# Kernel tuning notes

Measured on AMD Instinct MI355X. Metric: run time of the kernel, lower is better.

## Reference

```python
"""One inference step (prompt group + sample group) of a 2-layer hybrid decoder trunk.

Each layer: x += W_out( concat[ DilatedSWA(h), RGLRU(h) ] ) with h = RMSNorm(x) and one
combined input projection whose columns are split into q|k|v (attention head group,
8 heads x 64) and x_rnn|gate (RG-LRU channel group, 512 wide, 8 diagonal blocks);
then x += SwiGLU(RMSNorm(x)). Final RMSNorm.

Inputs:
  x_prompt   (BATCH, SEQ, D_MODEL)        positions 0..SEQ-1
  x_sample   (DEC_BATCH, DEC_SEQ, D_MODEL) positions PAST_LEN..PAST_LEN+DEC_SEQ-1
  cache_k    (DEPTH, DEC_BATCH, W_BUF, N_ATT_HEADS, HEAD_DIM)  rotated keys of the last
             W_BUF = min(MAX_WINDOW, PAST_LEN) positions (oldest first)
  cache_v    (DEPTH, DEC_BATCH, W_BUF, N_ATT_HEADS, HEAD_DIM)
  state_conv (DEPTH, DEC_BATCH, CONV_WIDTH-1, D_RNN)  last conv input rows
  state_h    (DEPTH, DEC_BATCH, D_RNN)                RG-LRU hidden state
  then weights (stacked over DEPTH).
Output tuple:
  y_prompt      (BATCH, SEQ, D_MODEL)
  y_sample      (DEC_BATCH, DEC_SEQ, D_MODEL)
  prompt_k      (DEPTH, BATCH, min(MAX_WINDOW, SEQ), N_ATT_HEADS, HEAD_DIM)
  prompt_v      (DEPTH, BATCH, min(MAX_WINDOW, SEQ), N_ATT_HEADS, HEAD_DIM)
  prompt_conv   (DEPTH, BATCH, CONV_WIDTH-1, D_RNN)
  prompt_h      (DEPTH, BATCH, D_RNN)
  sample_k      (DEPTH, DEC_BATCH, W_BUF, N_ATT_HEADS, HEAD_DIM)  updated window buffer
  sample_v      (DEPTH, DEC_BATCH, W_BUF, N_ATT_HEADS, HEAD_DIM)
  sample_conv   (DEPTH, DEC_BATCH, CONV_WIDTH-1, D_RNN)
  sample_h      (DEPTH, DEC_BATCH, D_RNN)
"""
import math
import jax, jax.numpy as jnp
from jax import lax

D_MODEL = 1024
BATCH = 1
SEQ = 16384
DEPTH = 2
DEC_BATCH = 32
DEC_SEQ = 4
PAST_LEN = 16384

HEAD_DIM = 64
D_ATT = D_MODEL // 2
N_ATT_HEADS = D_ATT // HEAD_DIM
D_RNN = D_MODEL - D_ATT
N_RNN_BLOCKS = 8
RNN_BLOCK = D_RNN // N_RNN_BLOCKS
CONV_WIDTH = 4
LRU_C = 8.0
DILATED_PATTERNS = ((128, 1), (512, 4), (2048, 16))
MAX_WINDOW = max(w for w, _ in DILATED_PATTERNS)
BAND = DILATED_PATTERNS[0][0] // DILATED_PATTERNS[0][1]
ROPE_THETA = 500000.0
ROT_DIM = HEAD_DIM // 4
D_FF = -(-8 * D_MODEL // (3 * 256)) * 256
D_IN = 3 * D_ATT + 2 * D_RNN
RMS_EPS = 1e-6


F32 = jnp.float32


def _rmsnorm(x, g):
    x32 = x.astype(F32)
    y = x32 * lax.rsqrt(jnp.mean(x32 * x32, axis=-1, keepdims=True) + RMS_EPS)
    return (y * g.astype(F32)).astype(x.dtype)


def _rope_partial(x, pos):
    half = ROT_DIM // 2
    inv = ROPE_THETA ** (-jnp.arange(half, dtype=F32) * 2.0 / ROT_DIM)
    ang = pos.astype(F32)[:, None] * inv[None, :]
    cos = jnp.cos(ang)[None, :, None, :]
    sin = jnp.sin(ang)[None, :, None, :]
    xr = x[..., :ROT_DIM].astype(F32)
    x1, x2 = xr[..., :half], xr[..., half:]
    rot = jnp.concatenate([x1 * cos - x2 * sin, x2 * cos + x1 * sin], axis=-1)
    return jnp.concatenate([rot.astype(x.dtype), x[..., ROT_DIM:]], axis=-1)


def _masked_softmax(s, valid):
    s = jnp.where(valid, s, -jnp.inf)
    m = jnp.max(s, axis=-1, keepdims=True)
    e = jnp.exp(s - m)
    den = jnp.sum(e, axis=-1, keepdims=True)
    return e / den, m[..., 0] + jnp.log(den[..., 0])


def _dilated_band_prompt(q, k, v, dil):
    B, S, H, E = q.shape
    span = dil * BAND
    Sp = -(-S // span) * span
    nb = Sp // span

    def blocks(t):
        t = jnp.pad(t, ((0, 0), (0, Sp - S), (0, 0), (0, 0)))
        return t.reshape(B, nb, BAND, dil, H, E)

    def with_prev(t):
        prev = jnp.pad(t, ((0, 0), (1, 0), (0, 0), (0, 0), (0, 0), (0, 0)))[:, :-1]
        return jnp.concatenate([prev, t], axis=2)

    qb = blocks(q)
    kk, vv = with_prev(blocks(k)), with_prev(blocks(v))
    s = jnp.einsum('bjarhe,bjcrhe->bjrhac', qb, kk) * (1.0 / math.sqrt(E))
    a = jnp.arange(BAND)[:, None]
    c = jnp.arange(2 * BAND)[None, :]
    dist = BAND + a - c
    band_ok = (dist >= 0) & (dist <= BAND)
    j = jnp.arange(nb)[:, None, None]
    valid = band_ok[None] & ((j > 0) | (c >= BAND)[None])
    p, lse = _masked_softmax(s, valid[None, :, None, None])
    o = jnp.einsum('bjrhac,bjcrhe->bjarhe', p, vv).reshape(B, Sp, H, E)[:, :S]
    lse = lse.transpose(0, 1, 4, 2, 3).reshape(B, Sp, H)[:, :S]
    return o, lse


def _dilated_gather_sample(q, kcat, vcat, dil, w_buf):
    B, T, H, E = q.shape
    i = jnp.arange(T)[:, None]
    mm = jnp.arange(BAND + 1)[None, :]
    idx = w_buf + i - dil * mm
    valid = idx >= 0
    idx = jnp.maximum(idx, 0)
    kg = kcat[:, idx]
    vg = vcat[:, idx]
    s = jnp.einsum('bthe,btmhe->bhtm', q, kg) * (1.0 / math.sqrt(E))
    p, lse = _masked_softmax(s, valid[None, None])
    o = jnp.einsum('bhtm,btmhe->bthe', p, vg)
    return o, lse.transpose(0, 2, 1)


def _merge_by_denominator(outs, lses):
    w = jax.nn.softmax(jnp.stack(lses, axis=0), axis=0)
    return jnp.sum(w[..., None] * jnp.stack(outs, axis=0), axis=0)


def _rglru(xc, h0, w_ga, b_ga, w_gx, b_gx, lam):
    B, T, _ = xc.shape
    x32 = xc.astype(F32)
    xb = x32.reshape(B, T, N_RNN_BLOCKS, RNN_BLOCK)
    r = jax.nn.sigmoid(jnp.einsum('btnc,ncd->btnd', xb, w_ga.astype(F32)).reshape(B, T, D_RNN) + b_ga.astype(F32))
    ig = jax.nn.sigmoid(jnp.einsum('btnc,ncd->btnd', xb, w_gx.astype(F32)).reshape(B, T, D_RNN) + b_gx.astype(F32))
    log_a = -LRU_C * r * jax.nn.softplus(-lam.astype(F32))
    a = jnp.exp(log_a)
    b = jnp.sqrt(-jnp.expm1(2.0 * log_a)) * (ig * x32)

    def step(h, ab):
        at, bt = ab
        h = at * h + bt
        return h, h

    h_last, hs = lax.scan(step, h0.astype(F32), (a.swapaxes(0, 1), b.swapaxes(0, 1)))
    return hs.swapaxes(0, 1), h_last


def _layer(x, pos, cache_k, cache_v, conv_state, h0,
           g1, w_in, conv_w, conv_b, w_ga, b_ga, w_gx, b_gx, lam, w_out,
           g2, w_fg, w_fu, w_fd, prompt):
    B, T, _ = x.shape
    hn = _rmsnorm(x, g1)
    z = hn @ w_in
    q, k, v, xr, yg = jnp.split(z, [D_ATT, 2 * D_ATT, 3 * D_ATT, 3 * D_ATT + D_RNN], axis=-1)
    q = _rope_partial(q.reshape(B, T, N_ATT_HEADS, HEAD_DIM), pos)
    k = _rope_partial(k.reshape(B, T, N_ATT_HEADS, HEAD_DIM), pos)
    v = v.reshape(B, T, N_ATT_HEADS, HEAD_DIM)
    q32 = q.astype(F32)
    if prompt:
        res = [_dilated_band_prompt(q32, k.astype(F32), v.astype(F32), d) for _, d in DILATED_PATTERNS]
        keep = min(MAX_WINDOW, T)
        new_k, new_v = k[:, T - keep:], v[:, T - keep:]
    else:
        w_buf = cache_k.shape[1]
        kcat = jnp.concatenate([cache_k, k], axis=1)
        vcat = jnp.concatenate([cache_v, v], axis=1)
        res = [_dilated_gather_sample(q32, kcat.astype(F32), vcat.astype(F32), d, w_buf) for _, d in DILATED_PATTERNS]
        new_k, new_v = kcat[:, T:], vcat[:, T:]
    att = _merge_by_denominator([o for o, _ in res], [l for _, l in res])
    att = att.astype(x.dtype).reshape(B, T, D_ATT)
    xpad = jnp.concatenate([conv_state, xr], axis=1)
    xc = sum(xpad[:, j:j + T] * conv_w[j] for j in range(CONV_WIDTH)) + conv_b
    new_conv = xpad[:, T:]
    hs, h_last = _rglru(xc, h0, w_ga, b_ga, w_gx, b_gx, lam)
    rnn = hs.astype(x.dtype) * jax.nn.gelu(yg, approximate=True)
    x = x + jnp.concatenate([att, rnn], axis=-1) @ w_out
    hf = _rmsnorm(x, g2)
    x = x + (jax.nn.silu(hf @ w_fg) * (hf @ w_fu)) @ w_fd
    return x, new_k, new_v, new_conv, h_last.astype(x.dtype)


def setup_inputs(seed: int = 0) -> dict:
    key = jax.random.key(seed)
    ks = jax.random.split(key, 24)
    w_buf = min(MAX_WINDOW, PAST_LEN)
    nrm = lambda k, shape, s: jax.random.normal(k, shape, F32) * s
    a0 = jax.random.uniform(ks[14], (DEPTH, D_RNN), F32, minval=0.9, maxval=0.999)
    sa = a0 ** (1.0 / LRU_C)
    return {
        "x_prompt": nrm(ks[0], (BATCH, SEQ, D_MODEL), 1.0),
        "x_sample": nrm(ks[1], (DEC_BATCH, DEC_SEQ, D_MODEL), 1.0),
        "cache_k": nrm(ks[2], (DEPTH, DEC_BATCH, w_buf, N_ATT_HEADS, HEAD_DIM), 1.0),
        "cache_v": nrm(ks[3], (DEPTH, DEC_BATCH, w_buf, N_ATT_HEADS, HEAD_DIM), 1.0),
        "state_conv": nrm(ks[4], (DEPTH, DEC_BATCH, CONV_WIDTH - 1, D_RNN), 1.0),
        "state_h": nrm(ks[5], (DEPTH, DEC_BATCH, D_RNN), 0.5),
        "norm1_g": 1.0 + nrm(ks[6], (DEPTH, D_MODEL), 0.01),
        "w_in": nrm(ks[7], (DEPTH, D_MODEL, D_IN), D_MODEL ** -0.5),
        "conv_w": nrm(ks[8], (DEPTH, CONV_WIDTH, D_RNN), CONV_WIDTH ** -0.5),
        "conv_b": nrm(ks[9], (DEPTH, D_RNN), 0.01),
        "w_gate_a": nrm(ks[10], (DEPTH, N_RNN_BLOCKS, RNN_BLOCK, RNN_BLOCK), RNN_BLOCK ** -0.5),
        "b_gate_a": nrm(ks[11], (DEPTH, D_RNN), 0.01),
        "w_gate_x": nrm(ks[12], (DEPTH, N_RNN_BLOCKS, RNN_BLOCK, RNN_BLOCK), RNN_BLOCK ** -0.5),
        "b_gate_x": nrm(ks[13], (DEPTH, D_RNN), 0.01),
        "lru_lambda": jnp.log(sa) - jnp.log1p(-sa),
        "w_out": nrm(ks[15], (DEPTH, D_MODEL, D_MODEL), D_MODEL ** -0.5),
        "norm2_g": 1.0 + nrm(ks[16], (DEPTH, D_MODEL), 0.01),
        "w_ffn_gate": nrm(ks[17], (DEPTH, D_MODEL, D_FF), D_MODEL ** -0.5),
        "w_ffn_up": nrm(ks[18], (DEPTH, D_MODEL, D_FF), D_MODEL ** -0.5),
        "w_ffn_down": nrm(ks[19], (DEPTH, D_FF, D_MODEL), D_FF ** -0.5),
        "final_norm_g": 1.0 + nrm(ks[20], (D_MODEL,), 0.01),
    }


def reference(x_prompt, x_sample, cache_k, cache_v, state_conv, state_h,
              norm1_g, w_in, conv_w, conv_b, w_gate_a, b_gate_a, w_gate_x, b_gate_x,
              lru_lambda, w_out, norm2_g, w_ffn_gate, w_ffn_up, w_ffn_down, final_norm_g):
    B, S, _ = x_prompt.shape
    T = x_sample.shape[1]
    pos_p = jnp.arange(S, dtype=jnp.int32)
    pos_s = PAST_LEN + jnp.arange(T, dtype=jnp.int32)
    xp, xs = x_prompt, x_sample
    pk, pv, pc, ph, sk, sv, sc, sh = [], [], [], [], [], [], [], []
    for l in range(DEPTH):
        w = (norm1_g[l], w_in[l], conv_w[l], conv_b[l], w_gate_a[l], b_gate_a[l],
             w_gate_x[l], b_gate_x[l], lru_lambda[l], w_out[l], norm2_g[l],
             w_ffn_gate[l], w_ffn_up[l], w_ffn_down[l])
        conv0 = jnp.zeros((B, CONV_WIDTH - 1, D_RNN), xp.dtype)
        h0 = jnp.zeros((B, D_RNN), xp.dtype)
        xp, k1, v1, c1, h1 = _layer(xp, pos_p, None, None, conv0, h0, *w, prompt=True)
        xs, k2, v2, c2, h2 = _layer(xs, pos_s, cache_k[l], cache_v[l], state_conv[l], state_h[l], *w, prompt=False)
        pk.append(k1); pv.append(v1); pc.append(c1); ph.append(h1)
        sk.append(k2); sv.append(v2); sc.append(c2); sh.append(h2)
    y_prompt = _rmsnorm(xp, final_norm_g)
    y_sample = _rmsnorm(xs, final_norm_g)
    return (y_prompt, y_sample,
            jnp.stack(pk), jnp.stack(pv), jnp.stack(pc), jnp.stack(ph),
            jnp.stack(sk), jnp.stack(sv), jnp.stack(sc), jnp.stack(sh))
```

## Files before the change

### kernel.hip

```cpp
#define MK_ONE_LAUNCH 1
#include <hip/hip_runtime.h>
#include <cstdio>
#include <cstdint>

namespace pg8 {
#define PG8_LAS __attribute__((address_space(3)))
typedef unsigned short bf16_t;
typedef short bf16x8 __attribute__((ext_vector_type(8)));
typedef float f32x4 __attribute__((ext_vector_type(4)));
typedef unsigned u32x4 __attribute__((ext_vector_type(4)));
constexpr int BM = 256, BK = 64, HALF = 128, HTB = HALF * BK * 2  , STAGE_BYTES = 8 * HTB, NXCD = 8, WGM = 8;

__host__ __device__ __forceinline__ int lds_byte(int r, int c) { const int st = (r >> 4) * 2 + (c >> 5), rr = r & 15, cc = c & 31, ob = rr * 64 + cc * 2; return st * 1024 + (ob ^ (((ob >> 9) & 1) << 5)); }
__host__ __device__ __forceinline__ void stage_rc(int b, int& R, int& C) { const int st = b / 1024, sb = b % 1024, swz = sb ^ (((sb >> 9) & 1) << 5); R = (st >> 1) * 16 + swz / 64; C = (st & 1) * 32 + (swz % 64) / 2; }
__host__ __device__ __forceinline__ int perm32(int rho) { const int n = rho >> 4, i = rho & 15; return 8 * (i >> 2) + 4 * n + (i & 3); }

struct Unit { int pm, pn; };
struct Gemm { const bf16_t* A; const bf16_t* Bt; int M, N, K; };

struct StaticOrder {
    int nM, nN, nwg, G, c;
    __host__ __device__ void init(int M, int N, int G_, int c_) { nM = M / BM; nN = N / BM; nwg = nM * nN; G = G_; c = c_; }
    __host__ __device__ bool next(int i, Unit& u) const {
        const long L = (long)i * G + c; if (L >= nwg) return false;
        int wgid = (int)L; { const int q = nwg / NXCD, r = nwg % NXCD, xcd = wgid % NXCD, off = wgid / NXCD; wgid = (xcd < r ? xcd * (q + 1) : r * (q + 1) + (xcd - r) * q) + off; }
        const int nig = WGM * nN, gid = wgid / nig, fm = gid * WGM, gsz = (nM - fm) < WGM ? (nM - fm) : WGM;
        u.pm = fm + ((wgid % nig) % gsz); u.pn = (wgid % nig) / gsz; return true;
    }
    __device__ __forceinline__ void a_ready(const Unit&) const {}
    __device__ __forceinline__ void done(const Unit&) const {}
};

__device__ __forceinline__ int opaque_tid() { int t = threadIdx.x; asm volatile("" : "+v"(t)); return t; }
__device__ __forceinline__ unsigned cvt_pk_bf16(float lo, float hi) { unsigned r; asm volatile("v_cvt_pk_bf16_f32 %0, %1, %2" : "=v"(r) : "v"(lo), "v"(hi)); return r; }

struct NoBg { struct Regs {}; __device__ __forceinline__ void begin(Regs&) const {} __device__ __forceinline__ void end(Regs&) const {} };
template <class Epi, class Sched, bool ALIGN_EPI = false, bool SP2 = false, class Bg = NoBg>
__device__ __forceinline__ void gemm_phase(PG8_LAS unsigned char* lds, const Gemm g, const Sched& S, const Epi& E, const Bg& B = Bg()) {
    const int tid = opaque_tid(), wid = __builtin_amdgcn_readfirstlane(tid >> 6), lane = tid & 63, wr = wid >> 2, wc = wid & 3, fr = lane & 15, fq = lane >> 4;
    const int K = g.K, nt = K / BK;
    unsigned voffA[2], voffB[2];
#pragma unroll
    for (int i = 0; i < 2; ++i) { int R, C; stage_rc(tid * 16 + i * 8192, R, C); const int Rb = Epi::PERM ? ((R & ~31) + perm32(R & 31)) : R;
        voffA[i] = (unsigned)(R * K + C) * 2u; voffB[i] = (unsigned)(Rb * K + C) * 2u; }
    const unsigned kstep = (unsigned)(BK * 2);
    const unsigned hstep = (unsigned)HALF * K * 2;
    const unsigned tstep = 2 * hstep;
    const __amdgpu_buffer_rsrc_t rsA = __builtin_amdgcn_make_buffer_rsrc((void*)g.A, 0, (int)((unsigned)g.M * (unsigned)K * 2u), 0x00020000);
    const __amdgpu_buffer_rsrc_t rsB = __builtin_amdgcn_make_buffer_rsrc((void*)g.Bt, 0, (int)((unsigned)g.N * (unsigned)K * 2u), 0x00020000);
    const unsigned ldsw = (unsigned)wid * 1024u;
    const int aoff = lds_byte(wr * 64 + fr, fq * 8), boff = lds_byte(wc * 32 + fr, fq * 8);
#define PG8_SA(b, h) (((b) * 2 + (h)) * HTB)
#define PG8_SB(b, h) ((4 + (b) * 2 + (h)) * HTB)
#define PG8_STAGE(bufoff, gbase, voff) do { _Pragma("unroll") for (int _i = 0; _i < 2; ++_i) \
        __builtin_amdgcn_raw_ptr_buffer_load_lds(PG8_RSRC_##voff, (PG8_LAS void*)(lds + (bufoff) + ldsw + _i * 8192), 16, (int)(voff)[_i], (int)(gbase), 0, 0); } while (0)
#define PG8_RSRC_voffA rsA
#define PG8_RSRC_voffB rsB
#define PG8_LDA(dst, b, h) do { _Pragma("unroll") for (int m = 0; m < 4; ++m) _Pragma("unroll") for (int k = 0; k < 2; ++k) dst[m][k] = *(const PG8_LAS bf16x8*)(lds + PG8_SA(b, h) + aoff + m * 2048 + k * 1024); } while (0)
#define PG8_LDB(dst, b, h) do { _Pragma("unroll") for (int n = 0; n < 2; ++n) _Pragma("unroll") for (int k = 0; k < 2; ++k) dst[n][k] = *(const PG8_LAS bf16x8*)(lds + PG8_SB(b, h) + boff + n * 2048 + k * 1024); } while (0)
#define PG8_MMA(ai, bj, At, Bt) do { __builtin_amdgcn_s_setprio(1); _Pragma("unroll") for (int m = 0; m < 4; ++m) _Pragma("unroll") for (int n = 0; n < 2; ++n) _Pragma("unroll") for (int k = 0; k < 2; ++k) \
        acc[ai][bj][m][n] = __builtin_amdgcn_mfma_f32_16x16x32_bf16(Bt[n][k], At[m][k], acc[ai][bj][m][n], 0, 0, 0); __builtin_amdgcn_s_setprio(0); } while (0)
#define PG8_WAIT_V(n) asm volatile("s_waitcnt vmcnt(" #n ")" ::: "memory")
#define PG8_WAIT_L(n) asm volatile("s_waitcnt lgkmcnt(" #n ")" ::: "memory")
#define PG8_BAR __builtin_amdgcn_s_barrier()
#define PG8_SCHED __builtin_amdgcn_sched_barrier(0)
    Unit cur, nxt; int ui = 0;
    if (!S.next(0, cur)) return;
    f32x4 acc[2][2][4][2];
#pragma unroll
    for (int a = 0; a < 2; ++a)
#pragma unroll
        for (int b = 0; b < 2; ++b)
#pragma unroll
            for (int m = 0; m < 4; ++m)
#pragma unroll
                for (int n = 0; n < 2; ++n) acc[a][b][m][n] = (f32x4){0.f, 0.f, 0.f, 0.f};
    bf16x8 At[4][2], B0[2][2], B1[2][2];
    unsigned cA = (unsigned)cur.pm * tstep, cB = (unsigned)cur.pn * tstep;
    S.a_ready(cur);
    if constexpr (SP2) {
        PG8_STAGE(PG8_SB(0, 0), cB, voffB); PG8_STAGE(PG8_SB(0, 1), cB + hstep, voffB); PG8_STAGE(PG8_SA(0, 0), cA, voffA); PG8_STAGE(PG8_SA(0, 1), cA + hstep, voffA);
        if (wr == 1) PG8_BAR;
        PG8_WAIT_V(2); PG8_BAR;
        PG8_STAGE(PG8_SB(1, 0), cB + kstep, voffB); PG8_STAGE(PG8_SA(1, 0), cA + kstep, voffA); PG8_STAGE(PG8_SB(1, 1), cB + hstep + kstep, voffB);
        PG8_WAIT_V(6); PG8_BAR;
    } else {
        PG8_STAGE(PG8_SB(0, 0), cB, voffB); PG8_STAGE(PG8_SA(0, 0), cA, voffA); PG8_STAGE(PG8_SB(0, 1), cB + hstep, voffB); PG8_STAGE(PG8_SA(0, 1), cA + hstep, voffA);
        if (wr == 1) PG8_BAR;
        PG8_WAIT_V(4); PG8_BAR;
        PG8_STAGE(PG8_SB(1, 0), cB + kstep, voffB); PG8_STAGE(PG8_SA(1, 0), cA + kstep, voffA); PG8_STAGE(PG8_SB(1, 1), cB + hstep + kstep, voffB);
        PG8_WAIT_V(6); PG8_BAR;
    }
    for (;;) {
        const bool has_next = S.next(ui + 1, nxt);
        const unsigned nA = has_next ? (unsigned)nxt.pm * tstep : cA, nB = has_next ? (unsigned)nxt.pn * tstep : cB;
        for (int t = 0; t < nt; t += 2) {
            const bool last = (t == nt - 2);
            const unsigned a1 = cA + (unsigned)(t + 1) * kstep;
            const unsigned a2 = last ? nA : cA + (unsigned)(t + 2) * kstep, b2 = last ? nB : cB + (unsigned)(t + 2) * kstep;
            const unsigned a3 = a2 + kstep, b3 = b2 + kstep;
            if (last && has_next) S.a_ready(nxt);
            if constexpr (SP2) {
            PG8_LDB(B0, 0, 0); PG8_LDB(B1, 0, 1); PG8_SCHED; PG8_LDA(At, 0, 0); PG8_STAGE(PG8_SA(1, 1), a1 + hstep, voffA);
            PG8_WAIT_V(8); PG8_WAIT_L(0); PG8_BAR; PG8_MMA(0, 0, At, B0); PG8_MMA(0, 1, At, B1); PG8_BAR; PG8_SCHED;
            PG8_LDA(At, 0, 1); PG8_STAGE(PG8_SB(0, 0), b2, voffB); PG8_STAGE(PG8_SB(0, 1), b2 + hstep, voffB); PG8_STAGE(PG8_SA(0, 0), a2, voffA);
            PG8_WAIT_V(8); PG8_WAIT_L(0); PG8_BAR; PG8_MMA(1, 0, At, B0); PG8_MMA(1, 1, At, B1); PG8_BAR; PG8_SCHED;
            PG8_LDB(B0, 1, 0); PG8_LDB(B1, 1, 1); PG8_SCHED; PG8_LDA(At, 1, 0); PG8_STAGE(PG8_SA(0, 1), a2 + hstep, voffA);
            PG8_WAIT_V(8); PG8_WAIT_L(0); PG8_BAR; PG8_MMA(0, 0, At, B0); PG8_MMA(0, 1, At, B1); PG8_BAR; PG8_SCHED;
            PG8_LDA(At, 1, 1); PG8_STAGE(PG8_SB(1, 0), b3, voffB); PG8_STAGE(PG8_SB(1, 1), b3 + hstep, voffB); PG8_STAGE(PG8_SA(1, 0), a3, voffA);
            PG8_WAIT_V(8); PG8_WAIT_L(0); PG8_BAR; PG8_MMA(1, 0, At, B0); PG8_MMA(1, 1, At, B1); PG8_BAR; PG8_SCHED;
            } else {
            PG8_LDB(B0, 0, 0); PG8_SCHED; PG8_LDA(At, 0, 0); PG8_STAGE(PG8_SA(1, 1), a1 + hstep, voffA);
            PG8_WAIT_L(8); PG8_BAR; PG8_WAIT_L(0); PG8_MMA(0, 0, At, B0); PG8_BAR; PG8_SCHED;
            PG8_LDB(B1, 0, 1); PG8_STAGE(PG8_SB(0, 0), b2, voffB);
            PG8_BAR; PG8_WAIT_L(0); PG8_MMA(0, 1, At, B1); PG8_BAR;
            PG8_LDA(At, 0, 1); PG8_STAGE(PG8_SA(0, 0), a2, voffA);
            PG8_BAR; PG8_WAIT_L(0); PG8_MMA(1, 0, At, B0); PG8_BAR; PG8_SCHED;
            PG8_STAGE(PG8_SB(0, 1), b2 + hstep, voffB);
            PG8_WAIT_V(6); PG8_BAR; PG8_MMA(1, 1, At, B1); PG8_BAR;
            PG8_LDB(B0, 1, 0); PG8_SCHED; PG8_LDA(At, 1, 0); PG8_STAGE(PG8_SA(0, 1), a2 + hstep, voffA);
            PG8_WAIT_L(8); PG8_BAR; PG8_WAIT_L(0); PG8_MMA(0, 0, At, B0); PG8_BAR; PG8_SCHED;
            PG8_LDB(B1, 1, 1); PG8_STAGE(PG8_SB(1, 0), b3, voffB);
            PG8_BAR; PG8_WAIT_L(0); PG8_MMA(0, 1, At, B1); PG8_BAR;
            PG8_LDA(At, 1, 1); PG8_STAGE(PG8_SA(1, 0), a3, voffA);
            PG8_BAR; PG8_WAIT_L(0); PG8_MMA(1, 0, At, B0); PG8_BAR; PG8_SCHED;
            PG8_STAGE(PG8_SB(1, 1), b3 + hstep, voffB);
            PG8_WAIT_V(6); PG8_BAR; PG8_MMA(1, 1, At, B1); PG8_BAR;
            }
        }
        if constexpr (ALIGN_EPI) { if (wr == 0) PG8_BAR; }
        if constexpr (!Epi::AFTER_DRAIN) { typename Bg::Regs bgr; E(acc, cur, wr, wc, fr, fq, ui, B, bgr); B.end(bgr); S.done(cur); }
        if (!has_next) break;
#pragma unroll
        for (int a = 0; a < 2; ++a)
#pragma unroll
            for (int b = 0; b < 2; ++b)
#pragma unroll
                for (int m = 0; m < 4; ++m)
#pragma unroll
                    for (int n = 0; n < 2; ++n) acc[a][b][m][n] = (f32x4){0.f, 0.f, 0.f, 0.f};
        cur = nxt; cA = nA; cB = nB; ++ui;
        if constexpr (ALIGN_EPI) { if (wr == 1) PG8_BAR; }
    }
    PG8_WAIT_V(0);
    if constexpr (!ALIGN_EPI) { if (wr == 0) PG8_BAR; }
    PG8_BAR;
#undef PG8_SA
#undef PG8_SB
#undef PG8_STAGE
#undef PG8_RSRC_voffA
#undef PG8_RSRC_voffB
#undef PG8_LDA
#undef PG8_LDB
#undef PG8_MMA
#undef PG8_WAIT_V
#undef PG8_WAIT_L
#undef PG8_BAR
#undef PG8_SCHED
}
}

#define LAS __attribute__((address_space(3)))
#define GAS __attribute__((address_space(1)))
typedef unsigned short bf16_t;
typedef short bf16x8 __attribute__((ext_vector_type(8)));
typedef short s16x4 __attribute__((ext_vector_type(4)));
typedef float f32x4 __attribute__((ext_vector_type(4)));
typedef float f32x16 __attribute__((ext_vector_type(16)));
typedef unsigned u32x4 __attribute__((ext_vector_type(4)));
typedef unsigned u32x2 __attribute__((ext_vector_type(2)));

constexpr int MP = 16384;
constexpr int MS = 128;
constexpr int MROWS = MP + MS;
constexpr int MTOT = 16640;
constexpr int DM = 1024, DIN = 2560, DA = 512, DR = 512, DFF = 2816, NGU = 2 * DFF;
constexpr int NH = 8, HD = 64, WBUF = 2048, NB = 32, NT = 4, NLAYER = 2;
constexpr int ROPE_ROWS = MP + NT;
constexpr float RMS_EPS = 1e-6f;
constexpr float QSCALE = 0.18033688011112042f;

constexpr size_t O_YP = 0, O_YS = 16777216, O_PK = 16908288, O_PV = 19005440, O_PC = 21102592, O_PH = 21105664,
                 O_SK = 21106688, O_SV = 88215552, O_SC = 155324416, O_SH = 155422720, O_END = 155455488;

constexpr size_t MiB = 1u << 20;
constexpr size_t WS_CTL = 0, CTL_ZERO_BYTES = 1 * MiB;
constexpr size_t WS_ROPE = 1 * MiB;
constexpr size_t WS_WGT = 3 * MiB;
constexpr size_t WS_SP = WS_WGT + 512 * 1024;
constexpr size_t WS_W = 5 * MiB, W_LAYER = 24 * MiB;
constexpr size_t W_IN = 0, W_OUT = 5242880, W_GU = 7340032, W_FD = 18874368;
constexpr size_t WS_SSQP = 53 * MiB, SSQP_STRIDE = 1114112;
constexpr size_t WS_QS = 59 * MiB;
constexpr size_t WS_XRS = WS_QS + 512 * 1024;
constexpr size_t WS_LSE = 60 * MiB;
constexpr size_t WS_XBA = 62 * MiB;
constexpr size_t WS_XBB = 95 * MiB;
constexpr size_t WS_X = 128 * MiB;
constexpr size_t WS_Q = 193 * MiB, WS_K = 210 * MiB, WS_V = 227 * MiB, WS_XR = 244 * MiB, WS_GY = 261 * MiB, WS_HL = 278 * MiB, WS_CA = 295 * MiB;
constexpr size_t WS_OG = 312 * MiB, OG_STRIDE = 16 * MiB;
constexpr size_t WS_MIX = 360 * MiB;
constexpr size_t WS_H = 393 * MiB;
constexpr size_t WS_AGGA = 483 * MiB, WS_AGGH = 484 * MiB, WS_CARRY = 485 * MiB;
constexpr size_t WS_ACC = 486 * MiB;
constexpr size_t WS_XP = 491 * MiB;
constexpr size_t WS_END = 556 * MiB;

constexpr int CW_BAR = 4096;
constexpr int CW_RG = 16384;

constexpr int LDS_BYTES = 155648;
constexpr int MISC_OFF = 150 * 1024;

struct Args { const float* in[21]; float* out; unsigned char* ws; int ph_lo, ph_hi; };
typedef const volatile __attribute__((address_space(4))) Args* KArgsPtr;
__device__ __forceinline__ KArgsPtr kargs() { return (KArgsPtr)__builtin_amdgcn_kernarg_segment_ptr(); }
#define LOAD_ARGS(a) Args a; { KArgsPtr k_ = kargs(); _Pragma("unroll") for (int i_ = 0; i_ < 21; ++i_) a.in[i_] = (const float*)k_->in[i_]; a.out = (float*)k_->out; a.ws = (unsigned char*)k_->ws; a.ph_lo = 0; a.ph_hi = 0; }
__device__ __forceinline__ bool phase_on(int k) { KArgsPtr k_ = kargs(); const int lo = k_->ph_lo, hi = k_->ph_hi; return lo <= k && k < hi; }

__device__ __forceinline__ unsigned f2bf(float f) { unsigned u = __builtin_bit_cast(unsigned, f); return (u + 0x7fffu + ((u >> 16) & 1u)) >> 16; }
__device__ __forceinline__ unsigned pk2(float lo, float hi) { return f2bf(lo) | (f2bf(hi) << 16); }
__device__ __forceinline__ float bf2f(unsigned short b) { return __builtin_bit_cast(float, (unsigned)b << 16); }
__device__ __forceinline__ unsigned cvtpk(float lo, float hi) { return pg8::cvt_pk_bf16(lo, hi); }
__device__ __forceinline__ float fexp2(float x) { return __builtin_amdgcn_exp2f(x); }
__device__ __forceinline__ float frcp(float x) { return __builtin_amdgcn_rcpf(x); }
__device__ __forceinline__ float sigmoidf_(float x) { return frcp(1.0f + fexp2(-1.4426950408889634f * x)); }
__device__ __forceinline__ float gelu_tanh(float x) {
    const float u = x * (1.0f + 0.044715f * x * x);
    return x * frcp(1.0f + fexp2(-2.3022081565f * u));
}
#define LDS_WAIT() asm volatile("s_waitcnt lgkmcnt(0)" ::: "memory")
#define VM_WAIT() asm volatile("s_waitcnt vmcnt(0)" ::: "memory")

using pg8::Unit;
__device__ __forceinline__ float row_rstd(const float* ssqp, int row) {
    const f32x4* p = (const f32x4*)(ssqp + (size_t)row * 16);
    const f32x4 a = p[0], b = p[1], c = p[2], d = p[3];
    const f32x4 s = (a + b) + (c + d);
    const float ss = (s[0] + s[1]) + (s[2] + s[3]);
    return 1.0f / sqrtf(ss * (1.0f / DM) + RMS_EPS);
}

constexpr int RSTD_OFF = 131072, RSTD_MAX_UNITS = 8;
template <class Sched>
__device__ __forceinline__ void fill_rstd_table(LAS unsigned char* lds, const float* ssqp  , const Sched& S) {
    const int tid = pg8::opaque_tid();
    Unit u;
    for (int i = 0; i < RSTD_MAX_UNITS && S.next(i, u); ++i) {
        const int row = u.pm * 256 + (tid >> 1);
        const f32x4* p = (const f32x4*)(ssqp + (size_t)row * 16) + (tid & 1) * 2;
        const f32x4 s = p[0] + p[1];
        float ss = (s[0] + s[1]) + (s[2] + s[3]);
        ss += __shfl_xor(ss, 1);
        if ((tid & 1) == 0) ((LAS float*)(lds + RSTD_OFF))[i * 256 + (tid >> 1)] = 1.0f / sqrtf(ss * (1.0f / DM) + RMS_EPS);
    }
    LDS_WAIT();
    __syncthreads();
}

struct PanelOrder {
    int j, R, nN;
    __device__ __forceinline__ bool next(int i, Unit& u) const { const int id = j + i * R; if (j < 0 || id >= nN) return false; u.pm = 0; u.pn = id; return true; }
    __device__ __forceinline__ void a_ready(const Unit&) const {}
    __device__ __forceinline__ void done(const Unit&) const {}
};

struct EpiG1 {
    static constexpr bool PERM = true, AFTER_DRAIN = false;
    LAS unsigned char* lds; unsigned char* ws; float* out; int l; int row0; bool samp;
    template <class Bg> __device__ __forceinline__ void operator()(const f32x4 (&acc)[2][2][4][2], const Unit& u, int wr, int wc, int fr, int fq, int ui, const Bg& B, typename Bg::Regs& bgr) const {
        const int sect = u.pn >> 1;
        const LAS float* rtab = (const LAS float*)(lds + RSTD_OFF) + ui * 256;
        const bool dorope = (sect <= 1) && ((wc & 1) == 0);
        const bool rl = dorope && (fq < 2);
        const int cbase = (u.pn & 1) * 256 + wc * 32;
        const int ca0 = cbase + (rl ? 4 * fq : 8 * fq), ca1 = cbase + (rl ? 8 + 4 * fq : 8 * fq + 4);
        const float* rope = (const float*)(ws + WS_ROPE) + 4 * (fq & 1);
        bf16_t* bdst = (bf16_t*)(ws + (sect == 0 ? WS_Q : sect == 1 ? WS_K : sect == 2 ? WS_V : sect == 3 ? WS_XR : WS_GY));
        float* pdst = out + (sect == 1 ? O_PK + (size_t)l * WBUF * 512 : sect == 2 ? O_PV + (size_t)l * WBUF * 512 : O_PC + (size_t)l * 3 * 512);
        const int prow0 = (sect == 3) ? (MP - 3) : (MP - WBUF);
        const bool has_p = (sect >= 1 && sect <= 3);
        float* sdst = (sect == 0) ? (float*)(ws + WS_QS) : (sect == 3) ? (float*)(ws + WS_XRS) : out + (sect == 1 ? O_SK : O_SV) + (size_t)l * NB * WBUF * 512;
        const float qs_ = (sect == 0) ? QSCALE : 1.0f;
#pragma unroll
        for (int ai = 0; ai < 2; ++ai) {
            if (ai == 1) { asm volatile("" ::: "memory"); B.begin(bgr); }
            if (samp && ai == 1) continue;
#pragma unroll
            for (int m = 0; m < 4; ++m) {
                const int rloc = ai * 128 + wr * 64 + m * 16 + fr, row = row0 + u.pm * 256 + rloc;
                const float rs = rtab[rloc];
                f32x4 cs = {1.f, 1.f, 1.f, 1.f}, sn = {0.f, 0.f, 0.f, 0.f};
                if (dorope) {
                    const int pos = samp ? (MP + (row & 3)) : row;
                    const float* rp = rope + (size_t)pos * 16;
                    cs = *(const f32x4*)rp; sn = *(const f32x4*)(rp + 8);
                }
#pragma unroll
                for (int bj = 0; bj < 2; ++bj) {
                    f32x4 v0 = acc[ai][bj][m][0] * rs, v1 = acc[ai][bj][m][1] * rs;
                    if (rl) { const f32x4 x1 = v0, x2 = v1; v0 = x1 * cs - x2 * sn; v1 = x2 * cs + x1 * sn; }
                    if (sect == 4) {
#pragma unroll
                        for (int e = 0; e < 4; ++e) { v0[e] = gelu_tanh(v0[e]); v1[e] = gelu_tanh(v1[e]); }
                    }
                    if (!samp || sect == 4) {
                        u32x2 w0, w1; w0.x = cvtpk(v0[0] * qs_, v0[1] * qs_); w0.y = cvtpk(v0[2] * qs_, v0[3] * qs_); w1.x = cvtpk(v1[0] * qs_, v1[1] * qs_); w1.y = cvtpk(v1[2] * qs_, v1[3] * qs_);
                        bf16_t* bp = bdst + (size_t)row * 512 + 128 * bj;
                        if (dorope) { *(u32x2*)(bp + ca0) = w0; *(u32x2*)(bp + ca1) = w1; }
                        else { *(u32x4*)(bp + ca0) = (u32x4){w0.x, w0.y, w1.x, w1.y}; }
                        if (has_p && row >= prow0) { float* o = pdst + (size_t)(row - prow0) * 512 + 128 * bj; *(f32x4*)(o + ca0) = v0; *(f32x4*)(o + ca1) = v1; }
                    } else {
                        const int s = row - MP;
                        const size_t srow = (sect == 1 || sect == 2) ? ((size_t)(s >> 2) * WBUF + (WBUF - NT) + (s & 3)) : (size_t)s;
                        float* o = sdst + srow * 512 + 128 * bj; *(f32x4*)(o + ca0) = v0; *(f32x4*)(o + ca1) = v1;
                    }
                }
                if (m & 1) asm volatile("" ::: "memory");
            }
        }
    }
};

struct EpiRes {
    static constexpr bool PERM = true, AFTER_DRAIN = false;
    const float* xin_p; const float* xin_s;
    const bf16_t* XBin; bf16_t* XBout; float* ssqp_out; int row0; bool samp;
    template <class Bg> __device__ __forceinline__ void operator()(const f32x4 (&acc)[2][2][4][2], const Unit& u, int wr, int wc, int fr, int fq, int ui, const Bg& B, typename Bg::Regs& bgr) const {
        const int cb = u.pn * 256 + wc * 32 + 8 * fq;
#pragma unroll
        for (int ai = 0; ai < 2; ++ai) {
            if (ai == 1) { asm volatile("" ::: "memory"); B.begin(bgr); }
            if (samp && ai == 1) continue;
#pragma unroll
            for (int m = 0; m < 4; ++m) {
                const int row = row0 + u.pm * 256 + ai * 128 + wr * 64 + m * 16 + fr;
                float ss = 0.f;
#pragma unroll
                for (int bj = 0; bj < 2; ++bj) {
                    const int c0 = cb + 128 * bj;
                    f32x4 a0, a1;
                    if (xin_p) { const float* xr_ = samp ? (xin_s + (size_t)(row - MP) * DM) : (xin_p + (size_t)row * DM); a0 = *(const f32x4*)(xr_ + c0); a1 = *(const f32x4*)(xr_ + c0 + 4); }
                    else { const u32x4 xw = *(const u32x4*)(XBin + (size_t)row * DM + c0);
                        a0 = (f32x4){__builtin_bit_cast(float, xw.x << 16), __builtin_bit_cast(float, xw.x & 0xffff0000u), __builtin_bit_cast(float, xw.y << 16), __builtin_bit_cast(float, xw.y & 0xffff0000u)};
                        a1 = (f32x4){__builtin_bit_cast(float, xw.z << 16), __builtin_bit_cast(float, xw.z & 0xffff0000u), __builtin_bit_cast(float, xw.w << 16), __builtin_bit_cast(float, xw.w & 0xffff0000u)}; }
                    const f32x4 v0 = acc[ai][bj][m][0] + a0, v1 = acc[ai][bj][m][1] + a1;
                    u32x4 w; w.x = cvtpk(v0[0], v0[1]); w.y = cvtpk(v0[2], v0[3]); w.z = cvtpk(v1[0], v1[1]); w.w = cvtpk(v1[2], v1[3]);
                    *(u32x4*)(XBout + (size_t)row * DM + c0) = w;
                    ss += (v0[0] * v0[0] + v0[1] * v0[1]) + (v0[2] * v0[2] + v0[3] * v0[3]) + (v1[0] * v1[0] + v1[1] * v1[1]) + (v1[2] * v1[2] + v1[3] * v1[3]);
                }
                ss += __shfl_xor(ss, 16); ss += __shfl_xor(ss, 32);
                if (fq == 0) ssqp_out[(size_t)row * 16 + u.pn * 4 + wc] = ss;
                if (m & 1) asm volatile("" ::: "memory");
            }
        }
    }
};

struct EpiG3 {
    static constexpr bool PERM = true, AFTER_DRAIN = false;
    LAS unsigned char* lds; bf16_t* H; int row0; bool samp;
    template <class Bg> __device__ __forceinline__ void operator()(const f32x4 (&acc)[2][2][4][2], const Unit& u, int wr, int wc, int fr, int fq, int ui, const Bg& B, typename Bg::Regs& bgr) const {
        const int c0 = u.pn * 128 + wc * 32 + 8 * fq;
        const LAS float* rtab = (const LAS float*)(lds + RSTD_OFF) + ui * 256;
#pragma unroll
        for (int ai = 0; ai < 2; ++ai) {
            if (ai == 1) { asm volatile("" ::: "memory"); B.begin(bgr); }
            if (samp && ai == 1) continue;
#pragma unroll
            for (int m = 0; m < 4; ++m) {
                const int row = row0 + u.pm * 256 + ai * 128 + wr * 64 + m * 16 + fr;
                const float rs = rtab[ai * 128 + wr * 64 + m * 16 + fr];
                float hv[8];
#pragma unroll
                for (int n = 0; n < 2; ++n)
#pragma unroll
                    for (int e = 0; e < 4; ++e) { const float g = acc[ai][0][m][n][e] * rs, up = acc[ai][1][m][n][e] * rs; hv[4 * n + e] = g * up * sigmoidf_(g); }
                u32x4 w; w.x = cvtpk(hv[0], hv[1]); w.y = cvtpk(hv[2], hv[3]); w.z = cvtpk(hv[4], hv[5]); w.w = cvtpk(hv[6], hv[7]);
                *(u32x4*)(H + (size_t)row * DFF + c0) = w;
                asm volatile("" ::: "memory");
            }
        }
    }
};

#define XB_TMO      128
#define XB_XCNT(j)  (256  + 64 * (j))
#define XB_XSUB(j)  (1280 + 64 * (j))
#define XB_XGEN(j)  (2304 + 64 * (j))
#define XB_TOP      3328
#define XB_TOPGEN   3392
#define XCD_BAR_WORDS 3456
#define XB_SPIN_CAP (1u << 18)
__device__ __forceinline__ unsigned xb_ld(unsigned* p)              { return __hip_atomic_load(p, __ATOMIC_RELAXED, __HIP_MEMORY_SCOPE_AGENT); }
__device__ __forceinline__ unsigned xb_add(unsigned* p, unsigned v) { return __hip_atomic_fetch_add(p, v, __ATOMIC_RELAXED, __HIP_MEMORY_SCOPE_AGENT); }
__device__ __forceinline__ unsigned xb_xcc_id() { return (unsigned)__builtin_amdgcn_s_getreg((3 << 11) | 20) & 0xFu; }
#define XB_SPIN(cond, bar) do { unsigned _sp = 0; while (cond) { __builtin_amdgcn_s_sleep(1); \
    if ((++_sp & 255u) == 0u) { if (xb_ld(&(bar)[XB_TMO])) break; if (_sp > XB_SPIN_CAP) { atomicAdd(&(bar)[XB_TMO], 1u); break; } } } } while (0)
struct XcdBarrier { unsigned* bar; unsigned x; volatile LAS unsigned* st; };
__device__ __forceinline__ XcdBarrier xcd_barrier_post(unsigned* bar, volatile LAS unsigned* st) {
    XcdBarrier b; b.bar = bar; b.x = xb_xcc_id(); b.st = st;
    if (threadIdx.x == 0) (void)xb_add(&bar[XB_XCNT(b.x)], 1u);
    return b;
}
__device__ __forceinline__ void xcd_barrier_complete(unsigned* bar, unsigned x, unsigned& nloc, unsigned& nx) {
    const unsigned G = gridDim.x * gridDim.y * gridDim.z;
    unsigned sum, cnt, mine, sp = 0u;
    for (;;) {
        sum = 0u; cnt = 0u; mine = 0u;
#pragma unroll
        for (unsigned j = 0; j < 16; ++j) { const unsigned c = xb_ld(&bar[XB_XCNT(j)]); sum += c; cnt += (c > 0u) ? 1u : 0u; mine = (j == x) ? c : mine; }
        if (sum == G) break;
        __builtin_amdgcn_s_sleep(1);
        if ((++sp & 255u) == 0u) { if (xb_ld(&bar[XB_TMO])) break; if (sp > XB_SPIN_CAP) { atomicAdd(&bar[XB_TMO], 1u); break; } }
    }
    nloc = mine > 0u ? mine : 1u; nx = cnt > 0u ? cnt : 1u;
}
__device__ __forceinline__ void xcd_barrier(const XcdBarrier& b) {
    asm volatile("s_waitcnt vmcnt(0)" ::: "memory");
    __syncthreads();
    if (threadIdx.x == 0) {
        unsigned* bar = b.bar;
        __builtin_amdgcn_s_waitcnt(0);
        unsigned nloc = b.st[0], nx = b.st[1];
        if (nloc == 0u) { xcd_barrier_complete(bar, b.x, nloc, nx); b.st[0] = nloc; b.st[1] = nx; }
        const unsigned old = xb_add(&bar[XB_XSUB(b.x)], 1u);
        const unsigned gen = old / nloc;
        if (old + 1u == (gen + 1u) * nloc) {
            __builtin_amdgcn_fence(__ATOMIC_RELEASE, "agent");
            asm volatile("s_waitcnt vmcnt(0)" ::: "memory");
            const unsigned og = xb_add(&bar[XB_TOP], 1u);
            const unsigned tg = og / nx;
            if (og + 1u == (tg + 1u) * nx) xb_add(&bar[XB_TOPGEN], 1u);
            else XB_SPIN(xb_ld(&bar[XB_TOPGEN]) == tg, bar);
            __builtin_amdgcn_fence(__ATOMIC_ACQUIRE, "agent");
            xb_add(&bar[XB_XGEN(b.x)], 1u);
            asm volatile("s_waitcnt vmcnt(0)" ::: "memory");
        } else {
            XB_SPIN(xb_ld(&bar[XB_XGEN(b.x)]) == gen, bar);
            __builtin_amdgcn_fence(__ATOMIC_ACQUIRE, "agent");
            asm volatile("s_waitcnt vmcnt(0)" ::: "memory");
        }
    }
    __syncthreads();
}

__device__ __forceinline__ float wave_sum(float v) {
#pragma unroll
    for (int o = 1; o < 64; o <<= 1) v += __shfl_xor(v, o);
    return v;
}
__device__ __forceinline__ float wave_max(float v) {
#pragma unroll
    for (int o = 1; o < 64; o <<= 1) v = fmaxf(v, __shfl_xor(v, o));
    return v;
}
__device__ __forceinline__ void transpose_item(const float* W, int K, int N, bf16_t* WT, int item, const float* g, int rowmode, LAS float* scr, int lane) {
    const int nblk = N / 32, kb = item / nblk, nb = item % nblk, k0 = 64 * kb, n0 = 32 * nb;
    {
        f32x4 v[8]; float gk[8];
#pragma unroll
        for (int i = 0; i < 8; ++i) { const int kk = (lane >> 3) + 8 * i; v[i] = *(const f32x4*)(W + (size_t)(k0 + kk) * N + n0 + 4 * (lane & 7)); gk[i] = g ? g[k0 + kk] : 1.0f; }
#pragma unroll
        for (int i = 0; i < 8; ++i) { const int kk = (lane >> 3) + 8 * i; LAS float* d = scr + kk * 33 + 4 * (lane & 7); d[0] = v[i][0] * gk[i]; d[1] = v[i][1] * gk[i]; d[2] = v[i][2] * gk[i]; d[3] = v[i][3] * gk[i]; }
    }
    LDS_WAIT(); asm volatile("" ::: "memory");
    const int c = lane & 7;
#pragma unroll
    for (int j = 0; j < 4; ++j) { const int n = (lane >> 3) + 8 * j; const LAS float* s = scr + (8 * c) * 33 + n;
        u32x4 o; o.x = pk2(s[0 * 33], s[1 * 33]); o.y = pk2(s[2 * 33], s[3 * 33]); o.z = pk2(s[4 * 33], s[5 * 33]); o.w = pk2(s[6 * 33], s[7 * 33]);
        const int nn = n0 + n; int row;
        if (rowmode == 0) row = nn;
        else if (rowmode == 3) { const int d = nn & 63; row = (nn < 1024 && d < 16) ? ((nn & ~15) + 8 * ((d >> 2) & 1) + 4 * (d >> 3) + (d & 3)) : nn; }
        else row = 256 * (nn >> 7) + (nn & 127) + (rowmode == 2 ? 128 : 0);
        *(u32x4*)(WT + (size_t)row * K + k0 + 8 * c) = o; }
    LDS_WAIT(); asm volatile("" ::: "memory");
}
__device__ __forceinline__ void xrow_to_bf16(const float* xrow, bf16_t* orow, float* ssq16, int lane) {
    f32x4 v[4]; float s = 0.f;
    if (xrow) {
        const f32x4* xr = (const f32x4*)xrow + lane;
#pragma unroll
        for (int j = 0; j < 4; ++j) { v[j] = xr[64 * j]; s += (v[j].x * v[j].x + v[j].y * v[j].y) + (v[j].z * v[j].z + v[j].w * v[j].w); }
    } else {
#pragma unroll
        for (int j = 0; j < 4; ++j) v[j] = (f32x4){0.f, 0.f, 0.f, 0.f};
    }
    s = wave_sum(s);
    unsigned long long* o8 = (unsigned long long*)orow + lane;
#pragma unroll
    for (int j = 0; j < 4; ++j) o8[64 * j] = (unsigned long long)pk2(v[j].x, v[j].y) | ((unsigned long long)pk2(v[j].z, v[j].w) << 32);
    if (lane < 16) ssq16[lane] = (lane == 0) ? s : 0.f;
}
__device__ __forceinline__ void sincos_d(double x, float& c, float& s) {
    const double k = __builtin_rint(x * 0.6366197723675814);
    double r = __builtin_fma(-k, 1.5707963267948966, x); r = __builtin_fma(-k, 6.123233995736766e-17, r);
    const int q = ((int)k) & 3;
    const double r2 = r * r;
    double sp = -7.6471637318198164759e-13; sp = sp * r2 + 1.6059043836821614599e-10; sp = sp * r2 - 2.5052108385441718775e-08; sp = sp * r2 + 2.7557319223985890653e-06;
    sp = sp * r2 - 1.9841269841269841270e-04; sp = sp * r2 + 8.3333333333333333333e-03; sp = sp * r2 - 1.6666666666666666667e-01; const double sn = r + r * r2 * sp;
    double cp = 4.7794773323873852974e-14; cp = cp * r2 - 1.1470745597729724714e-11; cp = cp * r2 + 2.0876756987868098979e-09; cp = cp * r2 - 2.7557319223985890653e-07;
    cp = cp * r2 + 2.4801587301587301587e-05; cp = cp * r2 - 1.3888888888888888889e-03; cp = cp * r2 + 4.1666666666666666667e-02; cp = cp * r2 - 0.5; const double cn = 1.0 + r2 * cp;
    const double sv = (q == 0) ? sn : (q == 1) ? cn : (q == 2) ? -sn : -cn;
    const double cv = (q == 0) ? cn : (q == 1) ? -sn : (q == 2) ? -cn : sn;
    c = (float)cv; s = (float)sv;
}

constexpr int WCV_I_IN = (DM / 64) * (DIN / 32), WCV_I_OUT = (DM / 64) * (DM / 32), WCV_I_F = (DM / 64) * (DFF / 32), WCV_I_D = (DFF / 64) * (DM / 32);
constexpr int WCV_I_LAYER = WCV_I_IN + WCV_I_OUT + 2 * WCV_I_F + WCV_I_D, WCV_TOTAL = NLAYER * WCV_I_LAYER, WCV_FIRST = WCV_I_LAYER;
__device__ __forceinline__ void weight_convert_items(const Args& a, LAS float* scr, int it0, int it1, int gw, int ngw, int lane) {
    unsigned char* ws = a.ws;
    for (int it = it0 + gw; it < it1; it += ngw) {
        const int l = it / WCV_I_LAYER; int r = it % WCV_I_LAYER;
        unsigned char* wl = ws + WS_W + (size_t)l * W_LAYER;
        if (r < WCV_I_IN) { transpose_item(a.in[7] + (size_t)l * DM * DIN, DM, DIN, (bf16_t*)(wl + W_IN), r, a.in[6] + l * DM, 3, scr, lane); continue; } r -= WCV_I_IN;
        if (r < WCV_I_OUT) { transpose_item(a.in[15] + (size_t)l * DM * DM, DM, DM, (bf16_t*)(wl + W_OUT), r, nullptr, 0, scr, lane); continue; } r -= WCV_I_OUT;
        if (r < WCV_I_F) { transpose_item(a.in[17] + (size_t)l * DM * DFF, DM, DFF, (bf16_t*)(wl + W_GU), r, a.in[16] + l * DM, 1, scr, lane); continue; } r -= WCV_I_F;
        if (r < WCV_I_F) { transpose_item(a.in[18] + (size_t)l * DM * DFF, DM, DFF, (bf16_t*)(wl + W_GU), r, a.in[16] + l * DM, 2, scr, lane); continue; } r -= WCV_I_F;
        transpose_item(a.in[19] + (size_t)l * DFF * DM, DFF, DM, (bf16_t*)(wl + W_FD), r, nullptr, 0, scr, lane);
    }
}
__device__ __forceinline__ void phase_prologue(const Args& a, LAS unsigned char* lds) {
    const int tid = pg8::opaque_tid(), lane = tid & 63, wave = __builtin_amdgcn_readfirstlane(tid >> 6);
    const int G = gridDim.x, gw = blockIdx.x * 8 + wave, NGW = G * 8;
    LAS float* scr = (LAS float*)(lds + wave * 16384);
    unsigned char* ws = a.ws;
    weight_convert_items(a, scr, 0, WCV_FIRST, gw, NGW, lane);
    {
        bf16_t* XBA = (bf16_t*)(ws + WS_XBA); float* ssq0 = (float*)(ws + WS_SSQP);
        for (int m = gw; m < MTOT; m += NGW) {
            const float* xr = (m < MP) ? (a.in[0] + (size_t)m * DM) : (m < MROWS) ? (a.in[1] + (size_t)(m - MP) * DM) : nullptr;
            xrow_to_bf16(xr, XBA + (size_t)m * DM, ssq0 + (size_t)m * 16, lane);
        }
    }
    const int gt = blockIdx.x * 512 + tid, NGT = G * 512;
    {
        float* rope = (float*)(ws + WS_ROPE);
        for (int e = gt; e < ROPE_ROWS * 8; e += NGT) {
            const int pos = e >> 3, i = e & 7;
            const double inv = (i == 0) ? 1.0 : (i == 1) ? 0.19392274474868576 : (i == 2) ? 0.03760603093086393 : (i == 3) ? 0.007292664737217109 :
                               (i == 4) ? 0.001414213562373095 : (i == 5) ? 0.0002742481756762073 : (i == 6) ? 5.318295896944988e-05 : 1.031338537721246e-05;
            float c, s; sincos_d((double)pos * inv, c, s);
            rope[(size_t)pos * 16 + i] = c; rope[(size_t)pos * 16 + 8 + i] = s;
        }
    }
    {
        bf16_t* wgt = (bf16_t*)(ws + WS_WGT);
        for (int e = gt; e < NLAYER * 2 * 8 * 64 * 64; e += NGT) {
            const int c = e & 63, d = (e >> 6) & 63, n = (e >> 12) & 7, gate = (e >> 15) & 1, l = e >> 16;
            const float* src = a.in[gate ? 12 : 10] + (size_t)((l * 8 + n) * 64 + c) * 64 + d;
            wgt[e] = (bf16_t)f2bf(*src);
        }
        float* sp = (float*)(ws + WS_SP);
        for (int e = gt; e < NLAYER * DR; e += NGT) { const float lam = a.in[14][e]; const float y = expf(-lam); sp[e] = (y < 0.03f) ? y * (1.0f - y * (0.5f - y * (0.33333333f - y * (0.25f - 0.2f * y)))) : logf(1.0f + y); }
    }
}

namespace cpy {
constexpr unsigned CPB = (unsigned)(WBUF - NT) * 2048u / 8192u;
constexpr unsigned NPIECE = 2u * NLAYER * NB * CPB;
constexpr unsigned NCHUNKS = NPIECE / 2u;
static_assert((WBUF - NT) * 2048 % 8192 == 0 && NPIECE % 2 == 0, "copy chunking");
#ifndef CPQ_G1A
#define CPQ_G1A 8u
#endif
#ifndef CPQ_G1B
#define CPQ_G1B 20u
#endif
#ifndef CPQ_G3
#define CPQ_G3 24u
#endif
constexpr unsigned BG_G1_WGS = 32, BG_G3_WGS = 8;
constexpr unsigned Q_G1A = CPQ_G1A, Q_G1B = CPQ_G1B, Q_G3 = CPQ_G3;
constexpr unsigned C1 = BG_G1_WGS * 8u * Q_G1A, C2 = C1 + BG_G3_WGS * 8u * Q_G3, C3 = C2 + BG_G1_WGS * 8u * Q_G1B, PIGGY0 = C3 + BG_G3_WGS * 8u * Q_G3;
static_assert(PIGGY0 <= NCHUNKS, "copy quotas");
constexpr int CW_COPYQ = 20480;
constexpr int LDS_NEXT = MISC_OFF + 128;
struct Bg {
    const float* ck; const float* cv; float* out; unsigned* q; LAS unsigned char* lds;
    struct Regs { f32x4 v[16]; unsigned id, nxt; };
    __device__ __forceinline__ void addr(unsigned p, const char*& src, char*& dst) const {
        const unsigned t = p / (NLAYER * NB * CPB), r = p - t * (NLAYER * NB * CPB), blk = r / CPB, k = r - blk * CPB;
        src = (const char*)(t ? cv : ck) + (size_t)blk * (WBUF * 2048u) + NT * 2048u + (size_t)k * 8192u;
        dst = (char*)(out + (t ? O_SV : O_SK)) + (size_t)blk * (WBUF * 2048u) + (size_t)k * 8192u;
    }
    __device__ __forceinline__ void init() const {}
    __device__ __forceinline__ void begin(Regs& r) const {
        const int tid = pg8::opaque_tid(), lane = tid & 63, w = __builtin_amdgcn_readfirstlane(tid >> 6);
        const unsigned k = (unsigned)__builtin_amdgcn_readfirstlane(((volatile LAS unsigned*)(lds + LDS_NEXT))[w]);
        r.id = PIGGY0 + (blockIdx.x * 8u + (unsigned)w) + k * (gridDim.x * 8u); r.nxt = k + 1u;
        if (r.id < NCHUNKS) {
#pragma unroll
            for (int h = 0; h < 2; ++h) { const char* s; char* d; addr(2u * r.id + h, s, d);
#pragma unroll
                for (int i = 0; i < 8; ++i) r.v[8 * h + i] = __builtin_nontemporal_load((const f32x4*)(s + i * 1024) + lane); }
        }
    }
    __device__ __forceinline__ void end(Regs& r) const {
        const int tid = pg8::opaque_tid(), lane = tid & 63, w = __builtin_amdgcn_readfirstlane(tid >> 6);
        if (r.id < NCHUNKS) {
#pragma unroll
            for (int h = 0; h < 2; ++h) { const char* s; char* d; addr(2u * r.id + h, s, d);
#pragma unroll
                for (int i = 0; i < 8; ++i) __builtin_nontemporal_store(r.v[8 * h + i], (f32x4*)(d + i * 1024) + lane); }
            if (lane == 0) ((LAS unsigned*)(lds + LDS_NEXT))[w] = r.nxt;
        }
    }
    __device__ __forceinline__ void stream(unsigned c0, unsigned n) const {
        const int lane = pg8::opaque_tid() & 63;
        for (unsigned c = c0; c < c0 + n && c < NCHUNKS; c += 2) {
            const bool two = (c + 1 < c0 + n) && (c + 1 < NCHUNKS);
            f32x4 va[16], vb[16];
#pragma unroll
            for (int h = 0; h < 2; ++h) { const char* s; char* d; addr(2u * c + h, s, d);
#pragma unroll
                for (int i = 0; i < 8; ++i) va[8 * h + i] = __builtin_nontemporal_load((const f32x4*)(s + i * 1024) + lane); }
            if (two) {
#pragma unroll
                for (int h = 0; h < 2; ++h) { const char* s; char* d; addr(2u * (c + 1) + h, s, d);
#pragma unroll
                    for (int i = 0; i < 8; ++i) vb[8 * h + i] = __builtin_nontemporal_load((const f32x4*)(s + i * 1024) + lane); }
            }
#pragma unroll
            for (int h = 0; h < 2; ++h) { const char* s; char* d; addr(2u * c + h, s, d);
#pragma unroll
                for (int i = 0; i < 8; ++i) __builtin_nontemporal_store(va[8 * h + i], (f32x4*)(d + i * 1024) + lane); }
            if (two) {
#pragma unroll
                for (int h = 0; h < 2; ++h) { const char* s; char* d; addr(2u * (c + 1) + h, s, d);
#pragma unroll
                    for (int i = 0; i < 8; ++i) __builtin_nontemporal_store(vb[8 * h + i], (f32x4*)(d + i * 1024) + lane); }
            }
        }
    }
    __device__ __forceinline__ void drain() const {
        Regs r;
        for (;;) { begin(r); if (r.id >= NCHUNKS) break; end(r); LDS_WAIT(); }
    }
};
}

namespace att {
constexpr int KCH = 6144;
constexpr int K_OFF = 0, V_OFF = 8 * KCH, VHALF = 384 * 64, WS_OFF = V_OFF + 2 * VHALF, OST_OFF = WS_OFF + 8 * 256, LDS_END = OST_OFF + 8 * 4096;
static_assert(LDS_END <= MISC_OFF, "attention LDS map");
typedef short v4i16_t __attribute__((ext_vector_type(4)));
__device__ __forceinline__ s16x4 vtr(const LAS unsigned char* p) { return __builtin_bit_cast(s16x4, __builtin_amdgcn_ds_read_tr16_b64_v4i16((LAS v4i16_t*)p)); }
__device__ __forceinline__ int crow(int r, int hi) { return (r & 3) + 8 * (r >> 2) + 4 * hi; }

template <class Bg> __device__ __forceinline__ void unit(LAS unsigned char* lds, const bf16_t* Q, const bf16_t* K, const bf16_t* V, bf16_t* O, float* LSE, int dsh, int r, int jb, int h, const Bg& B) {
    const int tid = pg8::opaque_tid(), lane = tid & 63, r32 = lane & 31, hi = lane >> 5;
    const int w = __builtin_amdgcn_readfirstlane(tid >> 6);
    const int i0 = jb * 256, kb = i0 - 128;
#pragma unroll
    for (int t = 0; t < 6; ++t) {
        int idx = kb + 64 * t + lane; idx = idx < 0 ? 0 : idx;
        const size_t tok = ((size_t)idx << dsh) + r;
        __builtin_amdgcn_global_load_lds((const unsigned*)(K + tok * 512 + h * 64 + w * 8), (LAS unsigned*)(lds + K_OFF + w * KCH + t * 1024), 16, 0, 0);
    }
#pragma unroll
    for (int t = 0; t < 6; ++t) {
        const int p = w * 6 + t, dh = p / 24, rg = p % 24;
        int idx = kb + 16 * rg + (lane >> 2); idx = idx < 0 ? 0 : idx;
        const size_t tok = ((size_t)idx << dsh) + r;
        __builtin_amdgcn_global_load_lds((const unsigned*)(V + tok * 512 + h * 64 + dh * 32 + (lane & 3) * 8), (LAS unsigned*)(lds + V_OFF + dh * VHALF + rg * 1024), 16, 0, 0);
    }
    const size_t qtok = ((size_t)(i0 + 32 * w + r32) << dsh) + r;
    bf16x8 qr[4];
#pragma unroll
    for (int d0 = 0; d0 < 4; ++d0) qr[d0] = *(const bf16x8*)(Q + qtok * 512 + h * 64 + d0 * 16 + hi * 8);
    VM_WAIT();
    __syncthreads();
    typename Bg::Regs bgr; B.begin(bgr);
    f32x16 p[5];
#pragma unroll
    for (int s = 0; s < 5; ++s) {
        const LAS unsigned char* kp = lds + K_OFF + hi * KCH + (32 * (w + s) + r32) * 16;
        f32x16 acc = {0.f, 0.f, 0.f, 0.f, 0.f, 0.f, 0.f, 0.f, 0.f, 0.f, 0.f, 0.f, 0.f, 0.f, 0.f, 0.f};
#pragma unroll
        for (int d0 = 0; d0 < 4; ++d0) { const bf16x8 kf = *(const LAS bf16x8*)(kp + d0 * 2 * KCH); acc = __builtin_amdgcn_mfma_f32_32x32x16_bf16(kf, qr[d0], acc, 0, 0, 0); }
        p[s] = acc;
    }
    const float NEG = -INFINITY;
#pragma unroll
    for (int rr = 0; rr < 16; ++rr) { const int kk = crow(rr, hi); if (kk < r32) p[0][rr] = NEG; if (kk > r32) p[4][rr] = NEG; }
    if (jb == 0) {
#pragma unroll
        for (int s = 0; s < 4; ++s) if (w + s <= 3) {
#pragma unroll
            for (int rr = 0; rr < 16; ++rr) p[s][rr] = NEG; }
    }
    float mx = p[4][0];
#pragma unroll
    for (int s = 0; s < 5; ++s)
#pragma unroll
        for (int rr = 0; rr < 16; ++rr) mx = fmaxf(mx, p[s][rr]);
    mx = fmaxf(mx, __shfl_xor(mx, 32));
    float ls = 0.f;
#pragma unroll
    for (int s = 0; s < 5; ++s)
#pragma unroll
        for (int rr = 0; rr < 16; ++rr) { const float e = fexp2(p[s][rr] - mx); p[s][rr] = e; ls += e; }
    ls += __shfl_xor(ls, 32);
    f32x16 o[2];
    o[0] = (f32x16){0.f, 0.f, 0.f, 0.f, 0.f, 0.f, 0.f, 0.f, 0.f, 0.f, 0.f, 0.f, 0.f, 0.f, 0.f, 0.f}; o[1] = o[0];
    const LAS unsigned char* vb = lds + V_OFF + ((lane >> 4) & 1) * 32 + (lane & 3) * 8 + (4 * hi + ((lane & 15) >> 2)) * 64;
#pragma unroll
    for (int s = 0; s < 5; ++s)
#pragma unroll
        for (int ks = 0; ks < 2; ++ks) {
            u32x4 pw; pw.x = cvtpk(p[s][8 * ks + 0], p[s][8 * ks + 1]); pw.y = cvtpk(p[s][8 * ks + 2], p[s][8 * ks + 3]); pw.z = cvtpk(p[s][8 * ks + 4], p[s][8 * ks + 5]); pw.w = cvtpk(p[s][8 * ks + 6], p[s][8 * ks + 7]);
            const bf16x8 pa = __builtin_bit_cast(bf16x8, pw);
            const LAS unsigned char* vrow = vb + (32 * (w + s) + 16 * ks) * 64;
#pragma unroll
            for (int d0 = 0; d0 < 2; ++d0) {
                const s16x4 lo = vtr(vrow + d0 * VHALF), hh = vtr(vrow + d0 * VHALF + 512);
                const bf16x8 vf = {lo[0], lo[1], lo[2], lo[3], hh[0], hh[1], hh[2], hh[3]};
                o[d0] = __builtin_amdgcn_mfma_f32_32x32x16_bf16(pa, vf, o[d0], 0, 0, 0);
            }
        }
    LAS float* wsf = (LAS float*)(lds + WS_OFF) + w * 64;
    if (hi == 0) wsf[r32] = ls;
    LDS_WAIT();
    LAS bf16_t* stg = (LAS bf16_t*)(lds + OST_OFF) + w * 2048;
#pragma unroll
    for (int rr = 0; rr < 16; ++rr) {
        const int orow = crow(rr, hi); const float rl = frcp(wsf[orow]);
        stg[orow * 64 + r32] = (bf16_t)f2bf(o[0][rr] * rl); stg[orow * 64 + 32 + r32] = (bf16_t)f2bf(o[1][rr] * rl);
    }
    LDS_WAIT();
#pragma unroll
    for (int i = 0; i < 4; ++i) {
        const int row = i * 8 + (lane >> 3), ch = lane & 7;
        const u32x4 v = *(const LAS u32x4*)(stg + row * 64 + ch * 8);
        const size_t tok = ((size_t)(i0 + 32 * w + row) << dsh) + r;
        *(u32x4*)(O + tok * 512 + h * 64 + ch * 8) = v;
    }
    if (hi == 0) LSE[qtok * 8 + h] = mx + __builtin_amdgcn_logf(ls);
    B.end(bgr);
    LDS_WAIT();
    __syncthreads();
}
}

namespace rg {
constexpr int XC_STRIDE = 1040;
constexpr int XC_BYTES = 64 * XC_STRIDE;
constexpr int NCHUNK = MP / 64;
__device__ __forceinline__ int crow(int r, int hi) { return (r & 3) + 8 * (r >> 2) + 4 * hi; }
__device__ __forceinline__ float expm1_(float x) {
    const float p = x * (1.0f + x * (0.5f + x * (0.16666667f + x * (0.041666668f + x * (0.008333334f + x * 0.0013888889f)))));
    return (x > -0.25f) ? p : (expf(x) - 1.0f);
}
__device__ __forceinline__ void task(LAS unsigned char* lds, const Args& a, int l, int tk) {
    const int tid = pg8::opaque_tid(), lane = tid & 63, r32 = lane & 31, hi = lane >> 5;
    const int w = __builtin_amdgcn_readfirstlane(tid >> 6);
    unsigned char* ws = a.ws;
    const bf16_t* XR = (const bf16_t*)(ws + WS_XR);
    bf16_t* HL = (bf16_t*)(ws + WS_HL); bf16_t* CA = (bf16_t*)(ws + WS_CA);
    const bf16_t* WT = (const bf16_t*)(ws + WS_WGT) + (size_t)l * (2 * 8 * 64 * 64);
    const float* cw = a.in[8] + l * 4 * DR; const float* cbias = a.in[9] + l * DR;
    const float* bga = a.in[11] + l * DR; const float* bgx = a.in[13] + l * DR; const float* sp = (const float*)(ws + WS_SP) + l * DR;
    float* AGGA = (float*)(ws + WS_AGGA) + (size_t)l * NCHUNK * DR; float* AGGH = (float*)(ws + WS_AGGH) + (size_t)l * NCHUNK * DR; float* CARRY = (float*)(ws + WS_CARRY) + (size_t)l * NCHUNK * DR;
    const int tg = tid >> 6, cg = tid & 63;
    const int t0 = tk * 64;
    {
        float cwj[4][8], cbv[8];
#pragma unroll
        for (int j = 0; j < 4; ++j) { const f32x4 x0 = *(const f32x4*)(cw + j * DR + cg * 8), x1 = *(const f32x4*)(cw + j * DR + cg * 8 + 4);
#pragma unroll
            for (int e = 0; e < 4; ++e) { cwj[j][e] = x0[e]; cwj[j][4 + e] = x1[e]; } }
        { const f32x4 x0 = *(const f32x4*)(cbias + cg * 8), x1 = *(const f32x4*)(cbias + cg * 8 + 4);
#pragma unroll
            for (int e = 0; e < 4; ++e) { cbv[e] = x0[e]; cbv[4 + e] = x1[e]; } }
        u32x4 raw[11];
#pragma unroll
        for (int j = 0; j < 11; ++j) { const int t = t0 + 8 * tg - 3 + j; raw[j] = (t >= 0) ? *(const u32x4*)(XR + (size_t)t * 512 + cg * 8) : (u32x4){0u, 0u, 0u, 0u}; }
#pragma unroll
        for (int tt = 0; tt < 8; ++tt) {
            float xc[8];
#pragma unroll
            for (int e = 0; e < 8; ++e) xc[e] = cbv[e];
#pragma unroll
            for (int j = 0; j < 4; ++j) {
                const u32x4 rw = raw[tt + j];
#pragma unroll
                for (int e2 = 0; e2 < 4; ++e2) { const unsigned wv = rw[e2]; xc[2 * e2] += cwj[j][2 * e2] * __builtin_bit_cast(float, wv << 16); xc[2 * e2 + 1] += cwj[j][2 * e2 + 1] * __builtin_bit_cast(float, wv & 0xffff0000u); }
            }
            u32x4 o; o.x = cvtpk(xc[0], xc[1]); o.y = cvtpk(xc[2], xc[3]); o.z = cvtpk(xc[4], xc[5]); o.w = cvtpk(xc[6], xc[7]);
            *(LAS u32x4*)(lds + (8 * tg + tt) * XC_STRIDE + cg * 16) = o;
        }
    }
    LDS_WAIT();
    __syncthreads();
#pragma unroll
    for (int nt = 0; nt < 2; ++nt) {
        const int c = 64 * w + 32 * nt + r32;
        f32x16 ar[2], ab[2];
#pragma unroll
        for (int mt = 0; mt < 2; ++mt) { ar[mt] = (f32x16){0.f, 0.f, 0.f, 0.f, 0.f, 0.f, 0.f, 0.f, 0.f, 0.f, 0.f, 0.f, 0.f, 0.f, 0.f, 0.f}; ab[mt] = ar[mt]; }
#pragma unroll
        for (int ks = 0; ks < 4; ++ks) {
            const bf16x8 ba = *(const bf16x8*)(WT + ((size_t)(0 * 8 + w) * 64 + 32 * nt + r32) * 64 + 16 * ks + 8 * hi);
            const bf16x8 bx = *(const bf16x8*)(WT + ((size_t)(1 * 8 + w) * 64 + 32 * nt + r32) * 64 + 16 * ks + 8 * hi);
#pragma unroll
            for (int mt = 0; mt < 2; ++mt) {
                const bf16x8 af = *(const LAS bf16x8*)(lds + (32 * mt + r32) * XC_STRIDE + (64 * w + 16 * ks + 8 * hi) * 2);
                ar[mt] = __builtin_amdgcn_mfma_f32_32x32x16_bf16(af, ba, ar[mt], 0, 0, 0);
                ab[mt] = __builtin_amdgcn_mfma_f32_32x32x16_bf16(af, bx, ab[mt], 0, 0, 0);
            }
        }
        const float vbga = bga[c] * -1.4426950408889634f, vbgx = bgx[c] * -1.4426950408889634f, vsp2 = sp[c] * (-8.0f * 1.4426950408889634f);
        LAS bf16_t* stg = (LAS bf16_t*)(lds + XC_BYTES) + w * 4096;
        LAS bf16_t* stgw = stg + 4 * hi * 32 + r32;
#pragma unroll
        for (int mt = 0; mt < 2; ++mt)
#pragma unroll
            for (int rr = 0; rr < 16; ++rr) {
                const int tkn = 32 * mt + crow(rr, hi);
                const float xcv = bf2f(*(const LAS bf16_t*)(lds + tkn * XC_STRIDE + c * 2));
                const float rg_ = frcp(1.0f + fexp2(ar[mt][rr] * -1.4426950408889634f + vbga)), ig_ = frcp(1.0f + fexp2(ab[mt][rr] * -1.4426950408889634f + vbgx));
                const float av = fexp2(rg_ * vsp2);
                const float bv = sqrtf(fmaxf(1.0f - av * av, 0.f)) * (ig_ * xcv);
                ar[mt][rr] = av; ab[mt][rr] = bv;
            }
        float GA[8], GH[8];
#pragma unroll
        for (int mt = 0; mt < 2; ++mt)
#pragma unroll
            for (int k = 0; k < 4; ++k) {
                float A = 1.f, H = 0.f;
#pragma unroll
                for (int e = 0; e < 4; ++e) { const float av = ar[mt][4 * k + e], bv = ab[mt][4 * k + e]; H = av * H + bv; A = A * av; ar[mt][4 * k + e] = A; ab[mt][4 * k + e] = H; }
                GA[mt * 4 + k] = A; GH[mt * 4 + k] = H;
            }
        float OA[8], OH[8];
#pragma unroll
        for (int q = 0; q < 8; ++q) { OA[q] = __shfl_xor(GA[q], 32); OH[q] = __shfl_xor(GH[q], 32); }
        float curH = 0.f, curA = 1.f;
#pragma unroll
        for (int mt = 0; mt < 2; ++mt)
#pragma unroll
            for (int k = 0; k < 4; ++k) {
                const int q = mt * 4 + k;
                const float ga0 = hi ? OA[q] : GA[q], gh0 = hi ? OH[q] : GH[q];
                const float ga1 = hi ? GA[q] : OA[q], gh1 = hi ? GH[q] : OH[q];
                const float midH = gh0 + ga0 * curH, midA = curA * ga0;
                const float cinH = hi ? midH : curH, cinA = hi ? midA : curA;
#pragma unroll
                for (int e = 0; e < 4; ++e) {
                    const float Al = ar[mt][4 * k + e], Hl = ab[mt][4 * k + e];
                    const float hv = Hl + Al * cinH, cav = Al * cinA;
                    stgw[(32 * mt + 8 * k + e) * 32] = (bf16_t)f2bf(hv); stgw[2048 + (32 * mt + 8 * k + e) * 32] = (bf16_t)f2bf(cav);
                }
                curH = gh1 + ga1 * midH; curA = midA * ga1;
            }
        if (hi == 0) { AGGA[(size_t)tk * DR + c] = curA; AGGH[(size_t)tk * DR + c] = curH; }
        LDS_WAIT();
#pragma unroll
        for (int i = 0; i < 4; ++i) {
            const int row = i * 16 + (lane >> 2), seg = lane & 3;
            const u32x4 vh = *(const LAS u32x4*)(stg + row * 32 + seg * 8), vc = *(const LAS u32x4*)(stg + 2048 + row * 32 + seg * 8);
            const size_t off = (size_t)(t0 + row) * 512 + 64 * w + 32 * nt + seg * 8;
            *(u32x4*)(HL + off) = vh; *(u32x4*)(CA + off) = vc;
        }
        LDS_WAIT();
    }
    VM_WAIT();
    __syncthreads();
    volatile LAS unsigned* flag = (volatile LAS unsigned*)(lds + MISC_OFF + 64);
    if (tid == 0) {
        __builtin_amdgcn_fence(__ATOMIC_RELEASE, "agent");
        asm volatile("s_waitcnt vmcnt(0)" ::: "memory");
        const unsigned old = __hip_atomic_fetch_add((unsigned*)(ws + WS_CTL) + CW_RG + 64 * l, 1u, __ATOMIC_RELAXED, __HIP_MEMORY_SCOPE_AGENT);
        const unsigned last = (old == (unsigned)(NCHUNK - 1)) ? 1u : 0u;
        if (last) { __builtin_amdgcn_fence(__ATOMIC_ACQUIRE, "agent"); asm volatile("s_waitcnt vmcnt(0)" ::: "memory"); }
        flag[0] = last;
    }
    LDS_WAIT();
    __syncthreads();
    if (flag[0]) {
        const int cq = tid & 127, sg = tid >> 7;
        const f32x4* pa = (const f32x4*)(AGGA + (size_t)(64 * sg) * DR) + cq; const f32x4* ph = (const f32x4*)(AGGH + (size_t)(64 * sg) * DR) + cq;
        f32x4 A = {1.f, 1.f, 1.f, 1.f}, H = {0.f, 0.f, 0.f, 0.f};
        for (int j0 = 0; j0 < 64; j0 += 8) {
            f32x4 va[8], vh[8];
#pragma unroll
            for (int j = 0; j < 8; ++j) { va[j] = pa[(size_t)(j0 + j) * 128]; vh[j] = ph[(size_t)(j0 + j) * 128]; }
#pragma unroll
            for (int j = 0; j < 8; ++j) { H = vh[j] + va[j] * H; A = A * va[j]; }
        }
        LAS f32x4* xa = (LAS f32x4*)lds; LAS f32x4* xh = xa + 512;
        xa[sg * 128 + cq] = A; xh[sg * 128 + cq] = H;
        LDS_WAIT();
        __syncthreads();
        f32x4 h = {0.f, 0.f, 0.f, 0.f};
        for (int s2 = 0; s2 < sg; ++s2) h = xh[s2 * 128 + cq] + xa[s2 * 128 + cq] * h;
        f32x4* pc = (f32x4*)(CARRY + (size_t)(64 * sg) * DR) + cq;
        for (int j0 = 0; j0 < 64; j0 += 8) {
            f32x4 va[8], vh[8];
#pragma unroll
            for (int j = 0; j < 8; ++j) { va[j] = pa[(size_t)(j0 + j) * 128]; vh[j] = ph[(size_t)(j0 + j) * 128]; }
#pragma unroll
            for (int j = 0; j < 8; ++j) { pc[(size_t)(j0 + j) * 128] = h; h = vh[j] + va[j] * h; }
        }
        if (sg == 3) *((f32x4*)(a.out + O_PH + (size_t)l * DR) + cq) = h;
    }
    __syncthreads();
}
}

__device__ __forceinline__ void phase_fin(const Args& a, int l, int wg, int nwg) {
    unsigned char* ws = a.ws;
    const bf16_t* OG = (const bf16_t*)(ws + WS_OG); const float* LSE = (const float*)(ws + WS_LSE);
    const bf16_t* HL = (const bf16_t*)(ws + WS_HL); const bf16_t* CA = (const bf16_t*)(ws + WS_CA); const bf16_t* GY = (const bf16_t*)(ws + WS_GY);
    const float* CARRY = (const float*)(ws + WS_CARRY) + (size_t)l * rg::NCHUNK * DR;
    bf16_t* MIX = (bf16_t*)(ws + WS_MIX);
    const size_t gt = (size_t)wg * 512 + pg8::opaque_tid(), NGT = (size_t)nwg * 512;
    for (size_t it = gt; it < (size_t)MP * 128; it += NGT) {
        const int tok = (int)(it >> 7), grp = (int)(it & 127);
#ifdef DBG_NO_ATT
        if (grp < 64) { *(u32x4*)(MIX + (size_t)tok * DM + grp * 8) = (u32x4){0u, 0u, 0u, 0u}; continue; }
#endif
#ifdef DBG_NO_RNN
        if (grp >= 64) { *(u32x4*)(MIX + (size_t)tok * DM + grp * 8) = (u32x4){0u, 0u, 0u, 0u}; continue; }
#endif
        if (grp < 64) {
            const int h = grp >> 3;
            const float l0 = LSE[(size_t)tok * 8 + h], l1 = LSE[(size_t)MP * 8 + (size_t)tok * 8 + h], l2 = LSE[(size_t)2 * MP * 8 + (size_t)tok * 8 + h];
            const float m = fmaxf(l0, fmaxf(l1, l2));
            float w0 = fexp2(l0 - m), w1 = fexp2(l1 - m), w2 = fexp2(l2 - m);
            const float inv = frcp(w0 + w1 + w2); w0 *= inv; w1 *= inv; w2 *= inv;
            const size_t off = (size_t)tok * 512 + grp * 8;
            const u32x4 o0 = *(const u32x4*)(OG + off), o1 = *(const u32x4*)(OG + (OG_STRIDE / 2) + off), o2 = *(const u32x4*)(OG + 2 * (OG_STRIDE / 2) + off);
            u32x4 r;
#pragma unroll
            for (int e = 0; e < 4; ++e) {
                const float lo = w0 * __builtin_bit_cast(float, o0[e] << 16) + w1 * __builtin_bit_cast(float, o1[e] << 16) + w2 * __builtin_bit_cast(float, o2[e] << 16);
                const float hh = w0 * __builtin_bit_cast(float, o0[e] & 0xffff0000u) + w1 * __builtin_bit_cast(float, o1[e] & 0xffff0000u) + w2 * __builtin_bit_cast(float, o2[e] & 0xffff0000u);
                r[e] = cvtpk(lo, hh);
            }
            *(u32x4*)(MIX + (size_t)tok * DM + grp * 8) = r;
        } else {
            const int cg = grp - 64;
            const size_t off = (size_t)tok * 512 + cg * 8;
            const u32x4 hl = *(const u32x4*)(HL + off), ca = *(const u32x4*)(CA + off), gy = *(const u32x4*)(GY + off);
            const float* cp = CARRY + (size_t)(tok >> 6) * DR + cg * 8;
            const f32x4 c0 = *(const f32x4*)cp, c1 = *(const f32x4*)(cp + 4);
            u32x4 r;
#pragma unroll
            for (int e = 0; e < 4; ++e) {
                const float clo = (e < 2) ? c0[2 * e] : c1[2 * e - 4], chi = (e < 2) ? c0[2 * e + 1] : c1[2 * e - 3];
                const float lo = (__builtin_bit_cast(float, hl[e] << 16) + __builtin_bit_cast(float, ca[e] << 16) * clo) * __builtin_bit_cast(float, gy[e] << 16);
                const float hh = (__builtin_bit_cast(float, hl[e] & 0xffff0000u) + __builtin_bit_cast(float, ca[e] & 0xffff0000u) * chi) * __builtin_bit_cast(float, gy[e] & 0xffff0000u);
                r[e] = cvtpk(lo, hh);
            }
            *(u32x4*)(MIX + (size_t)tok * DM + 512 + cg * 8) = r;
        }
    }
}

__device__ __forceinline__ void dbg_zero_sample_mix(const Args& a, int lo_col, int hi_col) {
    bf16_t* MIX = (bf16_t*)(a.ws + WS_MIX);
    for (size_t i = (size_t)blockIdx.x * 512 + threadIdx.x; i < (size_t)MS * DM; i += (size_t)gridDim.x * 512) { const int c = (int)(i & 1023); if (c >= lo_col && c < hi_col) MIX[(size_t)MP * DM + i] = 0; }
}
namespace sat {
constexpr int NE = 388, NG = 97;
__device__ __forceinline__ const float* row_ptr(const float* cache, const float* fresh, int t, int e) {
    const int ee = e < 387 ? e : 0, g = ee / 129, m = ee - g * 129;
    const int j = WBUF + t - (m << (2 * g));
    return (j >= WBUF) ? (fresh + (size_t)(j - WBUF) * 512) : (cache + (size_t)j * 512);
}
__device__ __forceinline__ void task(LAS unsigned char* lds, const Args& a, int l, int b, int h) {
    const int tid = pg8::opaque_tid(), lane = tid & 63, slot = lane >> 4, d4 = lane & 15;
    const int w = __builtin_amdgcn_readfirstlane(tid >> 6), t = w >> 1, half = w & 1;
    unsigned char* ws = a.ws;
    LAS float* qsh = (LAS float*)lds;
    LAS float* sc = qsh + 256;
    LAS float* sums = sc + 4 * NE;
    LAS float* part = sums + 16;
    if (tid < 256) qsh[tid] = ((const float*)(ws + WS_QS))[(size_t)(b * 4 + (tid >> 6)) * 512 + h * 64 + (tid & 63)] * 0.125f;
    LDS_WAIT();
    __syncthreads();
    const size_t cbase = ((size_t)(l * NB + b) * WBUF) * 512 + h * 64;
    const float* ck = a.in[2] + cbase; const float* cv = a.in[3] + cbase;
    const float* nk = a.out + O_SK + cbase + (size_t)(WBUF - NT) * 512; const float* nv = a.out + O_SV + cbase + (size_t)(WBUF - NT) * 512;
    const f32x4 qv = *(const LAS f32x4*)(qsh + t * 64 + 4 * d4);
    for (int g0 = half; g0 < NG; g0 += 16) {
        f32x4 kv[8];
#pragma unroll
        for (int i = 0; i < 8; ++i) { const int grp = g0 + 2 * i; const int e = 4 * (grp < NG ? grp : 0) + slot; kv[i] = *(const f32x4*)(row_ptr(ck, nk, t, e) + 4 * d4); }
#pragma unroll
        for (int i = 0; i < 8; ++i) {
            const int grp = g0 + 2 * i;
            float s = (kv[i][0] * qv[0] + kv[i][1] * qv[1]) + (kv[i][2] * qv[2] + kv[i][3] * qv[3]);
            s += __shfl_xor(s, 1); s += __shfl_xor(s, 2); s += __shfl_xor(s, 4); s += __shfl_xor(s, 8);
            const int e = 4 * grp + slot;
            if (grp < NG && d4 == 0) sc[t * NE + e] = (e < 387) ? s : -INFINITY;
        }
    }
    LDS_WAIT();
    __syncthreads();
    if (w < 4) {
        float mx = -INFINITY;
        for (int e = lane; e < NE; e += 64) mx = fmaxf(mx, sc[w * NE + e]);
        mx = wave_max(mx);
        float sum = 0.f;
        for (int e = lane; e < NE; e += 64) { const float pe = expf(sc[w * NE + e] - mx); sc[w * NE + e] = pe; sum += pe; }
        sum = wave_sum(sum);
        if (lane == 0) sums[w] = sum;
    }
    LDS_WAIT();
    __syncthreads();
    f32x4 acc = {0.f, 0.f, 0.f, 0.f};
    for (int g0 = half; g0 < NG; g0 += 16) {
        f32x4 vv[8]; float pe[8];
#pragma unroll
        for (int i = 0; i < 8; ++i) { const int grp = g0 + 2 * i; const int e = 4 * (grp < NG ? grp : 0) + slot; vv[i] = *(const f32x4*)(row_ptr(cv, nv, t, e) + 4 * d4); pe[i] = (grp < NG) ? sc[t * NE + e] : 0.f; }
#pragma unroll
        for (int i = 0; i < 8; ++i) acc += vv[i] * pe[i];
    }
#pragma unroll
    for (int c = 0; c < 4; ++c) { acc[c] += __shfl_xor(acc[c], 16); acc[c] += __shfl_xor(acc[c], 32); }
    if (lane < 16) *(LAS f32x4*)(part + w * 64 + 4 * lane) = acc;
    LDS_WAIT();
    __syncthreads();
    if (tid < 256) {
        const int tt = tid >> 6, d = tid & 63;
        const float o = (part[(2 * tt) * 64 + d] + part[(2 * tt + 1) * 64 + d]) / sums[tt];
        ((bf16_t*)(ws + WS_MIX))[(size_t)(MP + b * 4 + tt) * DM + h * 64 + d] = (bf16_t)f2bf(o);
    }
    __syncthreads();
}
}

__device__ __forceinline__ void srglru_task(LAS unsigned char* lds, const Args& a, int l, int b) {
    const int c = pg8::opaque_tid();
    unsigned char* ws = a.ws;
    const float* xrs = (const float*)(ws + WS_XRS) + (size_t)b * 4 * DR;
    const float* sconv = a.in[4] + (size_t)(l * NB + b) * 3 * DR;
    float xp[7];
#pragma unroll
    for (int j = 0; j < 3; ++j) xp[j] = sconv[j * DR + c];
#pragma unroll
    for (int j = 0; j < 4; ++j) xp[3 + j] = xrs[j * DR + c];
    const float* cw = a.in[8] + l * 4 * DR;
    const float w0 = cw[c], w1 = cw[DR + c], w2 = cw[2 * DR + c], w3 = cw[3 * DR + c], cb = a.in[9][l * DR + c];
    float xc[4];
    LAS float* xcs = (LAS float*)lds;
    __syncthreads();
#pragma unroll
    for (int t = 0; t < 4; ++t) { xc[t] = w0 * xp[t] + w1 * xp[t + 1] + w2 * xp[t + 2] + w3 * xp[t + 3] + cb; xcs[t * DR + c] = xc[t]; }
    LDS_WAIT();
    __syncthreads();
    const int n = c >> 6, d = c & 63;
    const float* wa = a.in[10] + (size_t)(l * 8 + n) * 4096 + d; const float* wx = a.in[12] + (size_t)(l * 8 + n) * 4096 + d;
    float pa[4] = {0.f, 0.f, 0.f, 0.f}, px[4] = {0.f, 0.f, 0.f, 0.f};
#pragma unroll 8
    for (int k = 0; k < 64; ++k) {
        const float va = wa[k * 64], vx = wx[k * 64];
#pragma unroll
        for (int t = 0; t < 4; ++t) { const float xv = xcs[t * DR + n * 64 + k]; pa[t] += xv * va; px[t] += xv * vx; }
    }
    const float vbga = a.in[11][l * DR + c], vbgx = a.in[13][l * DR + c], vsp = ((const float*)(ws + WS_SP))[l * DR + c];
    float h = a.in[5][(size_t)(l * NB + b) * DR + c];
    const bf16_t* GY = (const bf16_t*)(ws + WS_GY); bf16_t* MIX = (bf16_t*)(ws + WS_MIX);
#pragma unroll
    for (int t = 0; t < 4; ++t) {
        const float rg_ = 1.0f / (1.0f + expf(-(pa[t] + vbga))), ig_ = 1.0f / (1.0f + expf(-(px[t] + vbgx)));
        const float la = -8.0f * rg_ * vsp;
        const float av = expf(la), bv = sqrtf(-rg::expm1_(2.0f * la)) * (ig_ * xc[t]);
        h = av * h + bv;
        const size_t row = (size_t)MP + b * 4 + t;
        MIX[row * DM + 512 + c] = (bf16_t)f2bf(h * bf2f(GY[row * 512 + c]));
    }
    a.out[O_SH + (size_t)(l * NB + b) * DR + c] = h;
#pragma unroll
    for (int j = 0; j < 3; ++j) a.out[O_SC + ((size_t)(l * NB + b) * 3 + j) * DR + c] = xp[4 + j];
    __syncthreads();
}

__device__ __forceinline__ void phase_final(const Args& a, int wg, int nwg) {
    unsigned char* ws = a.ws;
    const int tid = pg8::opaque_tid(), lane = tid & 63, wave = tid >> 6;
    const int gw = wg * 8 + wave, NGW = nwg * 8;
    const bf16_t* XB = (const bf16_t*)(ws + WS_XBA); const float* ssqp = (const float*)(ws + WS_SSQP + 4 * SSQP_STRIDE);
    const float* gf = a.in[20];
    f32x4 g0[2], g1[2];
#pragma unroll
    for (int j = 0; j < 2; ++j) { g0[j] = *((const f32x4*)gf + 2 * lane + 128 * j); g1[j] = *((const f32x4*)gf + 2 * lane + 128 * j + 1); }
    for (int m = gw; m < MP; m += NGW) {
        const float rs = row_rstd(ssqp, m);
        f32x4* o = (f32x4*)(a.out + O_YP + (size_t)m * DM);
#pragma unroll
        for (int j = 0; j < 2; ++j) {
            const u32x4 xw = *((const u32x4*)(XB + (size_t)m * DM) + lane + 64 * j);
            const f32x4 a0 = {__builtin_bit_cast(float, xw.x << 16), __builtin_bit_cast(float, xw.x & 0xffff0000u), __builtin_bit_cast(float, xw.y << 16), __builtin_bit_cast(float, xw.y & 0xffff0000u)};
            const f32x4 a1 = {__builtin_bit_cast(float, xw.z << 16), __builtin_bit_cast(float, xw.z & 0xffff0000u), __builtin_bit_cast(float, xw.w << 16), __builtin_bit_cast(float, xw.w & 0xffff0000u)};
            o[2 * lane + 128 * j] = a0 * rs * g0[j]; o[2 * lane + 128 * j + 1] = a1 * rs * g1[j];
        }
    }
}
__device__ __forceinline__ void skinny_down(const Args& a, int l) {
    unsigned char* ws = a.ws;
    const int tid = pg8::opaque_tid(), lane = tid & 63, i = lane & 15, kq = lane >> 4;
    const int w = __builtin_amdgcn_readfirstlane(tid >> 6);
    const bf16_t* Hs = (const bf16_t*)(ws + WS_H) + (size_t)MP * DFF;
    const bf16_t* Wt = (const bf16_t*)(ws + WS_W + (size_t)l * W_LAYER + W_FD);
    float* ACC = (float*)(ws + WS_ACC);
    for (int it = blockIdx.x; it < 256; it += gridDim.x) {
        const int ns = it & 31, ks = it >> 5;
        const bf16_t* ap = Hs + (size_t)(16 * w + i) * DFF + ks * 352 + 8 * kq;
        const bf16_t* bp = Wt + (size_t)(32 * ns + i) * DFF + ks * 352 + 8 * kq;
        bf16x8 af[11], b0[11], b1[11];
#pragma unroll
        for (int s = 0; s < 11; ++s) { af[s] = *(const bf16x8*)(ap + 32 * s); b0[s] = *(const bf16x8*)(bp + 32 * s); b1[s] = *(const bf16x8*)(bp + (size_t)16 * DFF + 32 * s); }
        f32x4 c0 = {0.f, 0.f, 0.f, 0.f}, c1 = c0;
#pragma unroll
        for (int s = 0; s < 11; ++s) { c0 = __builtin_amdgcn_mfma_f32_16x16x32_bf16(af[s], b0[s], c0, 0, 0, 0); c1 = __builtin_amdgcn_mfma_f32_16x16x32_bf16(af[s], b1[s], c1, 0, 0, 0); }
        float* o = ACC + (size_t)ks * MS * DM + (size_t)(16 * w + 4 * kq) * DM + 32 * ns + i;
#pragma unroll
        for (int r = 0; r < 4; ++r) { o[(size_t)r * DM] = c0[r]; o[(size_t)r * DM + 16] = c1[r]; }
    }
}
__device__ __forceinline__ void sample_final(const Args& a) {
    unsigned char* ws = a.ws;
    const int tid = pg8::opaque_tid(), lane = tid & 63, wave = tid >> 6;
    const bf16_t* XB = (const bf16_t*)(ws + WS_XBB) + (size_t)MP * DM; const float* ACC = (const float*)(ws + WS_ACC);
    const float* gf = a.in[20];
    for (int s = blockIdx.x * 8 + wave; s < MS; s += gridDim.x * 8) {
        f32x4 v[4]; float ss = 0.f;
#pragma unroll
        for (int j = 0; j < 2; ++j) {
            const u32x4 xw = *((const u32x4*)(XB + (size_t)s * DM) + lane + 64 * j);
            v[2 * j] = (f32x4){__builtin_bit_cast(float, xw.x << 16), __builtin_bit_cast(float, xw.x & 0xffff0000u), __builtin_bit_cast(float, xw.y << 16), __builtin_bit_cast(float, xw.y & 0xffff0000u)};
            v[2 * j + 1] = (f32x4){__builtin_bit_cast(float, xw.z << 16), __builtin_bit_cast(float, xw.z & 0xffff0000u), __builtin_bit_cast(float, xw.w << 16), __builtin_bit_cast(float, xw.w & 0xffff0000u)};
#pragma unroll
            for (int ks = 0; ks < 8; ++ks) { const f32x4* ap = (const f32x4*)(ACC + (size_t)ks * MS * DM + (size_t)s * DM) + 2 * lane + 128 * j; v[2 * j] += ap[0]; v[2 * j + 1] += ap[1]; }
            ss += (v[2 * j].x * v[2 * j].x + v[2 * j].y * v[2 * j].y) + (v[2 * j].z * v[2 * j].z + v[2 * j].w * v[2 * j].w) + (v[2 * j + 1].x * v[2 * j + 1].x + v[2 * j + 1].y * v[2 * j + 1].y) + (v[2 * j + 1].z * v[2 * j + 1].z + v[2 * j + 1].w * v[2 * j + 1].w);
        }
        ss = wave_sum(ss);
        const float rs = 1.0f / sqrtf(ss * (1.0f / DM) + RMS_EPS);
#pragma unroll
        for (int j = 0; j < 2; ++j) { f32x4* o = (f32x4*)(a.out + O_YS + (size_t)s * DM) + 2 * lane + 128 * j; const f32x4* gp = (const f32x4*)gf + 2 * lane + 128 * j; o[0] = v[2 * j] * rs * gp[0]; o[1] = v[2 * j + 1] * rs * gp[1]; }
    }
}

constexpr int N_PHASES = 16;
#ifndef MK_ONE_LAUNCH
#define MK_ONE_LAUNCH 1
#endif

__global__ void __launch_bounds__(512, 2) mk_fwd(Args a_unused) {
    extern __shared__ __attribute__((aligned(16))) unsigned char lds_raw[];
    LAS unsigned char* lds = (LAS unsigned char*)lds_raw;
    { const int tid0 = threadIdx.x; for (int u = tid0; u < (LDS_BYTES - MISC_OFF) / 4; u += 512) ((LAS unsigned*)(lds + MISC_OFF))[u] = 0u; }
    __syncthreads();
#ifndef REPM
#define REPM 0
#endif
#define NREP(b) (((REPM >> (b)) & 1) ? 2 : 1)
#define IN(k) phase_on(k)
#define MAKE_BG(a) const cpy::Bg bg{a.in[2], a.in[3], a.out, (unsigned*)(a.ws + WS_CTL) + cpy::CW_COPYQ, lds}
#if MK_ONE_LAUNCH
    { XcdBarrier b0 = xcd_barrier_post((unsigned*)((unsigned char*)kargs()->ws + WS_CTL) + CW_BAR, (volatile LAS unsigned*)(lds + MISC_OFF + 32)); (void)b0; }
#define SEAM(k) do { if (IN(k) && IN((k) + 1)) { XcdBarrier b_; b_.bar = (unsigned*)((unsigned char*)kargs()->ws + WS_CTL) + CW_BAR; b_.x = xb_xcc_id(); b_.st = (volatile LAS unsigned*)(lds + MISC_OFF + 32); xcd_barrier(b_); } } while (0)
#else
#define SEAM(k) do { } while (0)
#endif
    const int bid = (int)blockIdx.x, G = (int)gridDim.x;

#define S_G1(jj, R) do { pg8::Gemm g{(const bf16_t*)(ws + WS_XBA) + (size_t)MP * DM, (const bf16_t*)(wl + W_IN), 256, DIN, DM}; PanelOrder S{jj, R, DIN / 256}; \
        fill_rstd_table(lds, (const float*)(ws + WS_SSQP + (size_t)(l == 0 ? 0 : 2) * SSQP_STRIDE) + (size_t)MP * 16, S); EpiG1 E{lds, ws, a.out, l, MP, true}; \
        pg8::gemm_phase<EpiG1, PanelOrder, true, true>(lds, g, S, E); } while (0)
#define S_G2(jj, R) do { pg8::Gemm g{(const bf16_t*)(ws + WS_MIX) + (size_t)MP * DM, (const bf16_t*)(wl + W_OUT), 256, DM, DM}; PanelOrder S{jj, R, DM / 256}; \
        EpiRes E{l == 0 ? a.in[0] : nullptr, a.in[1], (const bf16_t*)(ws + WS_XBA), (bf16_t*)(ws + WS_XBB), (float*)(ws + WS_SSQP + (size_t)(l == 0 ? 1 : 3) * SSQP_STRIDE), MP, true}; \
        pg8::gemm_phase<EpiRes, PanelOrder, true, true>(lds, g, S, E); } while (0)
#define S_G3(jj, R) do { pg8::Gemm g{(const bf16_t*)(ws + WS_XBB) + (size_t)MP * DM, (const bf16_t*)(wl + W_GU), 256, NGU, DM}; PanelOrder S{jj, R, NGU / 256}; \
        fill_rstd_table(lds, (const float*)(ws + WS_SSQP + (size_t)(l == 0 ? 1 : 3) * SSQP_STRIDE) + (size_t)MP * 16, S); EpiG3 E{lds, (bf16_t*)(ws + WS_H), MP, true}; \
        pg8::gemm_phase<EpiG3, PanelOrder, true, true>(lds, g, S, E); } while (0)
#define S_G4(jj, R, LL) do { unsigned char* wl4_ = ws + WS_W + (size_t)(LL) * W_LAYER; pg8::Gemm g{(const bf16_t*)(ws + WS_H) + (size_t)MP * DFF, (const bf16_t*)(wl4_ + W_FD), 256, DM, DFF}; PanelOrder S{jj, R, DM / 256}; \
        EpiRes E{nullptr, nullptr, (const bf16_t*)(ws + WS_XBB), (bf16_t*)(ws + WS_XBA), (float*)(ws + WS_SSQP + (size_t)((LL) == 0 ? 2 : 4) * SSQP_STRIDE), MP, true}; \
        pg8::gemm_phase<EpiRes, PanelOrder, true, true>(lds, g, S, E); } while (0)

    if (IN(0)) for (int rep_ = 0; rep_ < NREP(0); ++rep_) { LOAD_ARGS(a); MAKE_BG(a); bg.init(); phase_prologue(a, lds); SEAM(0); }
#ifdef DBG_EXTRA_BARRIERS
    for (int eb_ = 0; eb_ < DBG_EXTRA_BARRIERS; ++eb_) { SEAM(0); }
#endif

    for (int l = 0; l < NLAYER; ++l) {
        const int pb = 1 + 6 * l;
        if (IN(pb)) for (int rep_ = 0; rep_ < NREP(1); ++rep_) {
            LOAD_ARGS(a); MAKE_BG(a); unsigned char* ws = a.ws; unsigned char* wl = ws + WS_W + (size_t)l * W_LAYER;
            const int jr = (bid >= G - 8) ? bid - (G - 8) : -1;
            const int NBG = (int)cpy::BG_G1_WGS, GP = G - 8 - NBG;
            if (bid < GP) {
                pg8::Gemm g{(const bf16_t*)(ws + WS_XBA), (const bf16_t*)(wl + W_IN), MP, DIN, DM}; pg8::StaticOrder S; S.init(MP, DIN, GP, bid);
                fill_rstd_table(lds, (const float*)(ws + WS_SSQP + (size_t)(l == 0 ? 0 : 2) * SSQP_STRIDE), S);
                EpiG1 E{lds, ws, a.out, l, 0, false};
                pg8::gemm_phase<EpiG1, pg8::StaticOrder, true, true>(lds, g, S, E);
            }
            if (bid >= GP && bid < G - 8) {
                const int tb = pg8::opaque_tid(), wv = __builtin_amdgcn_readfirstlane(tb >> 6), bw = (bid - GP) * 8 + wv;
                if (l == 0) weight_convert_items(a, (LAS float*)(lds + wv * 16384), WCV_FIRST, WCV_TOTAL, bw, NBG * 8, tb & 63);
                if (l == 0) bg.stream((unsigned)bw * cpy::Q_G1A, cpy::Q_G1A); else bg.stream(cpy::C2 + (unsigned)bw * cpy::Q_G1B, cpy::Q_G1B);
            }
            if (l == 0) { S_G1(jr, 8); }
            if (l == 1) { S_G4(jr, 8, 0); }
            SEAM(pb);
        }
        if (IN(pb + 1)) for (int rep_ = 0; rep_ < NREP(2); ++rep_) {
            LOAD_ARGS(a); MAKE_BG(a); unsigned char* ws = a.ws; unsigned char* wl = ws + WS_W + (size_t)l * W_LAYER;
            const int R = (l == 0) ? 0 : 10, Gp = G - R;
            if (bid < Gp) {
                for (int r2_ = 0; r2_ < NREP(8); ++r2_) for (int t = bid; t < rg::NCHUNK; t += Gp) rg::task(lds, a, l, t);
                if (l == 0 && bid >= 64 && bid < 64 + NB) srglru_task(lds, a, l, bid - 64);
                __syncthreads();
                for (int r2_ = 0; r2_ < NREP(10); ++r2_) for (int u = bid; u < 1536; u += Gp) {
                    const int g = u >> 9, rem = u & 511, h = rem & 7, rj = rem >> 3;
                    const int dsh = 2 * g, bpc = 64 >> dsh, r = rj / bpc, jb = rj % bpc;
                    att::unit(lds, (const bf16_t*)(ws + WS_Q), (const bf16_t*)(ws + WS_K), (const bf16_t*)(ws + WS_V),
                              (bf16_t*)(ws + WS_OG + (size_t)g * OG_STRIDE), (float*)(ws + WS_LSE) + (size_t)g * MP * 8, dsh, r, jb, h, bg);
                }
                __syncthreads();
                if (l == 0) for (int r2_ = 0; r2_ < NREP(11); ++r2_) for (int t = bid; t < NB * NH; t += Gp) sat::task(lds, a, l, t >> 3, t & 7);
            }
            if (l == 1) { S_G1(bid >= Gp ? bid - Gp : -1, 10); }
            SEAM(pb + 1);
        }
        if (IN(pb + 2)) for (int rep_ = 0; rep_ < NREP(3); ++rep_) {
            LOAD_ARGS(a); MAKE_BG(a); unsigned char* ws = a.ws; unsigned char* wl = ws + WS_W + (size_t)l * W_LAYER;
            const int R = (l == 0) ? 4 : 0, Gp = G - R;
            if (bid < Gp) {
                if (l == 1) { if (bid < NB) srglru_task(lds, a, l, bid); __syncthreads(); for (int t = bid; t < NB * NH; t += Gp) sat::task(lds, a, l, t >> 3, t & 7); }
                phase_fin(a, l, bid, Gp);
            }
            if (l == 0) { S_G2(bid >= Gp ? bid - Gp : -1, 4); }
            SEAM(pb + 2);
        }
        if (IN(pb + 3)) for (int rep_ = 0; rep_ < NREP(4); ++rep_) {
            LOAD_ARGS(a); MAKE_BG(a); unsigned char* ws = a.ws; unsigned char* wl = ws + WS_W + (size_t)l * W_LAYER;
            pg8::Gemm g{(const bf16_t*)(ws + WS_MIX), (const bf16_t*)(wl + W_OUT), MP, DM, DM}; pg8::StaticOrder S; S.init(MP, DM, G, bid);
            EpiRes E{l == 0 ? a.in[0] : nullptr, a.in[1], (const bf16_t*)(ws + WS_XBA), (bf16_t*)(ws + WS_XBB), (float*)(ws + WS_SSQP + (size_t)(l == 0 ? 1 : 3) * SSQP_STRIDE), 0, false};
            pg8::gemm_phase<EpiRes, pg8::StaticOrder, true, true>(lds, g, S, E);
            SEAM(pb + 3);
        }
        if (IN(pb + 4)) for (int rep_ = 0; rep_ < NREP(5); ++rep_) {
            LOAD_ARGS(a); MAKE_BG(a); unsigned char* ws = a.ws; unsigned char* wl = ws + WS_W + (size_t)l * W_LAYER;
            const int jr = (bid >= G - 8) ? bid - (G - 8) : -1;
            const int NBG = (int)cpy::BG_G3_WGS, GP = G - 8 - NBG;
            if (bid < GP) {
                pg8::Gemm g{(const bf16_t*)(ws + WS_XBB), (const bf16_t*)(wl + W_GU), MP, NGU, DM}; pg8::StaticOrder S; S.init(MP, NGU, GP, bid);
                fill_rstd_table(lds, (const float*)(ws + WS_SSQP + (size_t)(l == 0 ? 1 : 3) * SSQP_STRIDE), S);
                EpiG3 E{lds, (bf16_t*)(ws + WS_H), 0, false};
                pg8::gemm_phase<EpiG3, pg8::StaticOrder, true, true>(lds, g, S, E);
            }
            if (bid >= GP && bid < G - 8) {
                const int tb = pg8::opaque_tid(), wv = __builtin_amdgcn_readfirstlane(tb >> 6), bw = (bid - GP) * 8 + wv;
                bg.stream((l == 0 ? cpy::C1 : cpy::C3) + (unsigned)bw * cpy::Q_G3, cpy::Q_G3);
            }
            if (l == 0) { S_G3(jr, 8); }
            if (l == 1) { S_G2(jr, 8); }
            SEAM(pb + 4);
        }
        if (IN(pb + 5)) for (int rep_ = 0; rep_ < NREP(6); ++rep_) {
            LOAD_ARGS(a); MAKE_BG(a); unsigned char* ws = a.ws; unsigned char* wl = ws + WS_W + (size_t)l * W_LAYER;
            pg8::Gemm g{(const bf16_t*)(ws + WS_H), (const bf16_t*)(wl + W_FD), MP, DM, DFF}; pg8::StaticOrder S; S.init(MP, DM, G, bid);
            EpiRes E{nullptr, nullptr, (const bf16_t*)(ws + WS_XBB), (bf16_t*)(ws + WS_XBA), (float*)(ws + WS_SSQP + (size_t)(l == 0 ? 2 : 4) * SSQP_STRIDE), 0, false};
            pg8::gemm_phase<EpiRes, pg8::StaticOrder, true, true>(lds, g, S, E);
            SEAM(pb + 5);
        }
    }
    if (IN(13)) {
        LOAD_ARGS(a); MAKE_BG(a); unsigned char* ws = a.ws; const int l = 1; unsigned char* wl = ws + WS_W + (size_t)l * W_LAYER;
        if (bid < G - 22) phase_final(a, bid, G - 22);
        { S_G3(bid >= G - 22 ? bid - (G - 22) : -1, 22); }
        SEAM(13);
    }
    if (IN(14)) { LOAD_ARGS(a); skinny_down(a, 1); SEAM(14); }
    if (IN(15)) { LOAD_ARGS(a); MAKE_BG(a); sample_final(a); bg.drain(); }
#undef IN
#undef SEAM
}

extern "C" void kernel_launch(void* const* d_in, const int* in_sizes, int n_in, void* d_out, int out_size, void* d_ws, size_t ws_size, hipStream_t stream) {
    static int grid = 0;
    if (grid == 0) {
        if (n_in != 21 || (size_t)out_size != O_END || ws_size < WS_END) { fprintf(stderr, "kernel_launch: unexpected shapes (n_in %d, out %d, ws %zu); nothing launched\n", n_in, out_size, ws_size); grid = -1; return; }
        int dev = 0, cus = 0, per_cu = 0;
        if (hipGetDevice(&dev) != hipSuccess || hipDeviceGetAttribute(&cus, hipDeviceAttributeMultiprocessorCount, dev) != hipSuccess) { grid = -1; return; }
        if (hipFuncSetAttribute((const void*)mk_fwd, hipFuncAttributeMaxDynamicSharedMemorySize, LDS_BYTES) != hipSuccess) { fprintf(stderr, "kernel_launch: hipFuncSetAttribute failed\n"); grid = -1; return; }
        if (hipOccupancyMaxActiveBlocksPerMultiprocessor(&per_cu, (const void*)mk_fwd, 512, LDS_BYTES) != hipSuccess || per_cu < 1) { fprintf(stderr, "kernel_launch: occupancy query says %d blocks per CU\n", per_cu); }
        (void)hipGetLastError();
        grid = cus;
    }
    if (grid < 0) return;
    hipMemsetAsync((char*)d_ws + WS_CTL, 0, CTL_ZERO_BYTES, stream);
    Args a{};
    for (int i = 0; i < 21; ++i) a.in[i] = (const float*)d_in[i];
    a.out = (float*)d_out; a.ws = (unsigned char*)d_ws;
#if MK_ONE_LAUNCH
    a.ph_lo = 0; a.ph_hi = N_PHASES;
    hipLaunchKernelGGL(mk_fwd, dim3(grid), dim3(512), LDS_BYTES, stream, a);
#else
    for (int p = 0; p < N_PHASES; ++p) { a.ph_lo = p; a.ph_hi = p + 1; hipLaunchKernelGGL(mk_fwd, dim3(grid), dim3(512), LDS_BYTES, stream, a); }
#endif
}
```

Before: 1.475 ms.

## Rework cache-copy chunking, pipeline copy across attention units, restructure attention and RG-LRU scan

Window-cache copy chunks now hold 14 KiB instead of two 8 KiB pieces, and the stream quotas are retuned. The piggy-back copy is software-pipelined: each attention unit first stores the previously loaded chunk and then loads the next one, so the loads stay in flight across units. Attention scores are recomputed in a second pass instead of holding five score tiles in registers, which lowers register pressure at the cost of extra MFMAs. The RG-LRU carry combine becomes a two-level hierarchical scan over 16 groups with prefix products, and the carry is applied in the fin phase, removing the single-workgroup serial combine.

Result: no change. 1.454 ms (-1.4%).

```diff
diff --git a/kernel.hip b/kernel.hip
--- a/kernel.hip
+++ b/kernel.hip
@@ -204,7 +204,9 @@
 constexpr size_t WS_AGGA = 483 * MiB, WS_AGGH = 484 * MiB, WS_CARRY = 485 * MiB;
 constexpr size_t WS_ACC = 486 * MiB;
 constexpr size_t WS_XP = 491 * MiB;
-constexpr size_t WS_END = 556 * MiB;
+constexpr size_t WS_PREA = 556 * MiB;
+constexpr size_t WS_GAGG = 557 * MiB;
+constexpr size_t WS_END = 558 * MiB;
 
 constexpr int CW_BAR = 4096;
 constexpr int CW_RG = 16384;
@@ -557,85 +559,68 @@
 }
 
 namespace cpy {
-constexpr unsigned CPB = (unsigned)(WBUF - NT) * 2048u / 8192u;
-constexpr unsigned NPIECE = 2u * NLAYER * NB * CPB;
-constexpr unsigned NCHUNKS = NPIECE / 2u;
-static_assert((WBUF - NT) * 2048 % 8192 == 0 && NPIECE % 2 == 0, "copy chunking");
+constexpr unsigned CR = 14, CPB = (unsigned)(WBUF - NT) * 2u / CR;
+static_assert((WBUF - NT) * 2 % CR == 0, "copy chunking");
+constexpr unsigned NCHUNKS = 2u * NLAYER * NB * CPB;
+constexpr int LDS_NEXT = MISC_OFF + 128;
 #ifndef CPQ_G1A
 #define CPQ_G1A 8u
 #endif
 #ifndef CPQ_G1B
-#define CPQ_G1B 20u
+#define CPQ_G1B 18u
 #endif
 #ifndef CPQ_G3
-#define CPQ_G3 24u
+#define CPQ_G3 32u
 #endif
 constexpr unsigned BG_G1_WGS = 32, BG_G3_WGS = 8;
 constexpr unsigned Q_G1A = CPQ_G1A, Q_G1B = CPQ_G1B, Q_G3 = CPQ_G3;
+static_assert(Q_G1A % 2 == 0 && Q_G1B % 2 == 0 && Q_G3 % 2 == 0, "stream() moves two chunks per trip");
 constexpr unsigned C1 = BG_G1_WGS * 8u * Q_G1A, C2 = C1 + BG_G3_WGS * 8u * Q_G3, C3 = C2 + BG_G1_WGS * 8u * Q_G1B, PIGGY0 = C3 + BG_G3_WGS * 8u * Q_G3;
 static_assert(PIGGY0 <= NCHUNKS, "copy quotas");
-constexpr int CW_COPYQ = 20480;
-constexpr int LDS_NEXT = MISC_OFF + 128;
 struct Bg {
-    const float* ck; const float* cv; float* out; unsigned* q; LAS unsigned char* lds;
-    struct Regs { f32x4 v[16]; unsigned id, nxt; };
-    __device__ __forceinline__ void addr(unsigned p, const char*& src, char*& dst) const {
-        const unsigned t = p / (NLAYER * NB * CPB), r = p - t * (NLAYER * NB * CPB), blk = r / CPB, k = r - blk * CPB;
-        src = (const char*)(t ? cv : ck) + (size_t)blk * (WBUF * 2048u) + NT * 2048u + (size_t)k * 8192u;
-        dst = (char*)(out + (t ? O_SV : O_SK)) + (size_t)blk * (WBUF * 2048u) + (size_t)k * 8192u;
-    }
-    __device__ __forceinline__ void init() const {}
+    const float* ck; const float* cv; float* out; LAS unsigned char* lds;
+    struct Regs { f32x4 v[CR]; unsigned id, nxt; };
+    __device__ __forceinline__ void addr(unsigned c, const char*& src, char*& dst) const {
+        const unsigned t = c / (NLAYER * NB * CPB), rr = c - t * (NLAYER * NB * CPB), blk = rr / CPB, k = rr - blk * CPB;
+        src = (const char*)(t ? cv : ck) + (size_t)blk * (WBUF * 2048u) + NT * 2048u + (size_t)k * (CR * 1024u);
+        dst = (char*)(out + (t ? O_SV : O_SK)) + (size_t)blk * (WBUF * 2048u) + (size_t)k * (CR * 1024u);
+    }
     __device__ __forceinline__ void begin(Regs& r) const {
         const int tid = pg8::opaque_tid(), lane = tid & 63, w = __builtin_amdgcn_readfirstlane(tid >> 6);
         const unsigned k = (unsigned)__builtin_amdgcn_readfirstlane(((volatile LAS unsigned*)(lds + LDS_NEXT))[w]);
-        r.id = PIGGY0 + (blockIdx.x * 8u + (unsigned)w) + k * (gridDim.x * 8u); r.nxt = k + 1u;
-        if (r.id < NCHUNKS) {
-#pragma unroll
-            for (int h = 0; h < 2; ++h) { const char* s; char* d; addr(2u * r.id + h, s, d);
-#pragma unroll
-                for (int i = 0; i < 8; ++i) r.v[8 * h + i] = __builtin_nontemporal_load((const f32x4*)(s + i * 1024) + lane); }
-        }
+        const unsigned id = PIGGY0 + (blockIdx.x * 8u + (unsigned)w) + k * (gridDim.x * 8u);
+        r.id = id < NCHUNKS ? id : NCHUNKS - 1u; r.nxt = id < NCHUNKS ? 1u : 0u;
+        const char* s; char* d; addr(r.id, s, d);
+#pragma unroll
+        for (int i = 0; i < (int)CR; ++i) r.v[i] = __builtin_nontemporal_load((const f32x4*)(s + i * 1024) + lane);
+        if (lane == 0) ((LAS unsigned*)(lds + LDS_NEXT))[w] = k + 1u;
     }
     __device__ __forceinline__ void end(Regs& r) const {
-        const int tid = pg8::opaque_tid(), lane = tid & 63, w = __builtin_amdgcn_readfirstlane(tid >> 6);
-        if (r.id < NCHUNKS) {
-#pragma unroll
-            for (int h = 0; h < 2; ++h) { const char* s; char* d; addr(2u * r.id + h, s, d);
-#pragma unroll
-                for (int i = 0; i < 8; ++i) __builtin_nontemporal_store(r.v[8 * h + i], (f32x4*)(d + i * 1024) + lane); }
-            if (lane == 0) ((LAS unsigned*)(lds + LDS_NEXT))[w] = r.nxt;
-        }
-    }
+        const int lane = pg8::opaque_tid() & 63;
+        const char* s; char* d; addr(r.id, s, d);
+#pragma unroll
+        for (int i = 0; i < (int)CR; ++i) __builtin_nontemporal_store(r.v[i], (f32x4*)(d + i * 1024) + lane);
+    }
+    __device__ __forceinline__ void prime(Regs& r) const { begin(r); }
+    __device__ __forceinline__ void rotate(Regs& r) const { end(r); begin(r); }
     __device__ __forceinline__ void stream(unsigned c0, unsigned n) const {
         const int lane = pg8::opaque_tid() & 63;
-        for (unsigned c = c0; c < c0 + n && c < NCHUNKS; c += 2) {
-            const bool two = (c + 1 < c0 + n) && (c + 1 < NCHUNKS);
-            f32x4 va[16], vb[16];
-#pragma unroll
-            for (int h = 0; h < 2; ++h) { const char* s; char* d; addr(2u * c + h, s, d);
-#pragma unroll
-                for (int i = 0; i < 8; ++i) va[8 * h + i] = __builtin_nontemporal_load((const f32x4*)(s + i * 1024) + lane); }
-            if (two) {
-#pragma unroll
-                for (int h = 0; h < 2; ++h) { const char* s; char* d; addr(2u * (c + 1) + h, s, d);
-#pragma unroll
-                    for (int i = 0; i < 8; ++i) vb[8 * h + i] = __builtin_nontemporal_load((const f32x4*)(s + i * 1024) + lane); }
-            }
-#pragma unroll
-            for (int h = 0; h < 2; ++h) { const char* s; char* d; addr(2u * c + h, s, d);
-#pragma unroll
-                for (int i = 0; i < 8; ++i) __builtin_nontemporal_store(va[8 * h + i], (f32x4*)(d + i * 1024) + lane); }
-            if (two) {
-#pragma unroll
-                for (int h = 0; h < 2; ++h) { const char* s; char* d; addr(2u * (c + 1) + h, s, d);
-#pragma unroll
-                    for (int i = 0; i < 8; ++i) __builtin_nontemporal_store(vb[8 * h + i], (f32x4*)(d + i * 1024) + lane); }
-            }
+        for (unsigned c = c0; c < c0 + n; c += 2) {
+            f32x4 va[CR], vb[CR];
+            const char *sa, *sb; char *da, *db; addr(c, sa, da); addr(c + 1, sb, db);
+#pragma unroll
+            for (int i = 0; i < (int)CR; ++i) va[i] = __builtin_nontemporal_load((const f32x4*)(sa + i * 1024) + lane);
+#pragma unroll
+            for (int i = 0; i < (int)CR; ++i) vb[i] = __builtin_nontemporal_load((const f32x4*)(sb + i * 1024) + lane);
+#pragma unroll
+            for (int i = 0; i < (int)CR; ++i) __builtin_nontemporal_store(va[i], (f32x4*)(da + i * 1024) + lane);
+#pragma unroll
+            for (int i = 0; i < (int)CR; ++i) __builtin_nontemporal_store(vb[i], (f32x4*)(db + i * 1024) + lane);
         }
     }
     __device__ __forceinline__ void drain() const {
         Regs r;
-        for (;;) { begin(r); if (r.id >= NCHUNKS) break; end(r); LDS_WAIT(); }
+        for (;;) { begin(r); end(r); LDS_WAIT(); if (!r.nxt) break; }
     }
 };
 }
@@ -648,7 +633,7 @@
 __device__ __forceinline__ s16x4 vtr(const LAS unsigned char* p) { return __builtin_bit_cast(s16x4, __builtin_amdgcn_ds_read_tr16_b64_v4i16((LAS v4i16_t*)p)); }
 __device__ __forceinline__ int crow(int r, int hi) { return (r & 3) + 8 * (r >> 2) + 4 * hi; }
 
-template <class Bg> __device__ __forceinline__ void unit(LAS unsigned char* lds, const bf16_t* Q, const bf16_t* K, const bf16_t* V, bf16_t* O, float* LSE, int dsh, int r, int jb, int h, const Bg& B) {
+template <class Bg> __device__ __forceinline__ void unit(LAS unsigned char* lds, const bf16_t* Q, const bf16_t* K, const bf16_t* V, bf16_t* O, float* LSE, int dsh, int r, int jb, int h, const Bg& B, typename Bg::Regs& bgr) {
     const int tid = pg8::opaque_tid(), lane = tid & 63, r32 = lane & 31, hi = lane >> 5;
     const int w = __builtin_amdgcn_readfirstlane(tid >> 6);
     const int i0 = jb * 256, kb = i0 - 128;
@@ -671,45 +656,36 @@
     for (int d0 = 0; d0 < 4; ++d0) qr[d0] = *(const bf16x8*)(Q + qtok * 512 + h * 64 + d0 * 16 + hi * 8);
     VM_WAIT();
     __syncthreads();
-    typename Bg::Regs bgr; B.begin(bgr);
-    f32x16 p[5];
+    B.rotate(bgr);
+    const float NEG = -INFINITY;
+#define ATT_SCORES(s, acc) do { const LAS unsigned char* kp_ = lds + K_OFF + hi * KCH + (32 * (w + (s)) + r32) * 16; \
+        acc = (f32x16){0.f, 0.f, 0.f, 0.f, 0.f, 0.f, 0.f, 0.f, 0.f, 0.f, 0.f, 0.f, 0.f, 0.f, 0.f, 0.f}; \
+        _Pragma("unroll") for (int d0 = 0; d0 < 4; ++d0) { const bf16x8 kf_ = *(const LAS bf16x8*)(kp_ + d0 * 2 * KCH); acc = __builtin_amdgcn_mfma_f32_32x32x16_bf16(kf_, qr[d0], acc, 0, 0, 0); } \
+          \
+        if ((s) == 0) { _Pragma("unroll") for (int rr = 0; rr < 16; ++rr) if (crow(rr, hi) < r32) acc[rr] = NEG; } \
+        if ((s) == 4) { _Pragma("unroll") for (int rr = 0; rr < 16; ++rr) if (crow(rr, hi) > r32) acc[rr] = NEG; } \
+        if (jb == 0 && (s) < 4 && w + (s) <= 3) { _Pragma("unroll") for (int rr = 0; rr < 16; ++rr) acc[rr] = NEG; } } while (0)
+    float mx = NEG;
 #pragma unroll
     for (int s = 0; s < 5; ++s) {
-        const LAS unsigned char* kp = lds + K_OFF + hi * KCH + (32 * (w + s) + r32) * 16;
-        f32x16 acc = {0.f, 0.f, 0.f, 0.f, 0.f, 0.f, 0.f, 0.f, 0.f, 0.f, 0.f, 0.f, 0.f, 0.f, 0.f, 0.f};
-#pragma unroll
-        for (int d0 = 0; d0 < 4; ++d0) { const bf16x8 kf = *(const LAS bf16x8*)(kp + d0 * 2 * KCH); acc = __builtin_amdgcn_mfma_f32_32x32x16_bf16(kf, qr[d0], acc, 0, 0, 0); }
-        p[s] = acc;
-    }
-    const float NEG = -INFINITY;
-#pragma unroll
-    for (int rr = 0; rr < 16; ++rr) { const int kk = crow(rr, hi); if (kk < r32) p[0][rr] = NEG; if (kk > r32) p[4][rr] = NEG; }
-    if (jb == 0) {
-#pragma unroll
-        for (int s = 0; s < 4; ++s) if (w + s <= 3) {
-#pragma unroll
-            for (int rr = 0; rr < 16; ++rr) p[s][rr] = NEG; }
-    }
-    float mx = p[4][0];
-#pragma unroll
-    for (int s = 0; s < 5; ++s)
-#pragma unroll
-        for (int rr = 0; rr < 16; ++rr) mx = fmaxf(mx, p[s][rr]);
+        f32x16 sc; ATT_SCORES(s, sc);
+#pragma unroll
+        for (int rr = 0; rr < 16; ++rr) mx = fmaxf(mx, sc[rr]);
+        __builtin_amdgcn_sched_barrier(0);
+    }
     mx = fmaxf(mx, __shfl_xor(mx, 32));
     float ls = 0.f;
-#pragma unroll
-    for (int s = 0; s < 5; ++s)
-#pragma unroll
-        for (int rr = 0; rr < 16; ++rr) { const float e = fexp2(p[s][rr] - mx); p[s][rr] = e; ls += e; }
-    ls += __shfl_xor(ls, 32);
     f32x16 o[2];
     o[0] = (f32x16){0.f, 0.f, 0.f, 0.f, 0.f, 0.f, 0.f, 0.f, 0.f, 0.f, 0.f, 0.f, 0.f, 0.f, 0.f, 0.f}; o[1] = o[0];
     const LAS unsigned char* vb = lds + V_OFF + ((lane >> 4) & 1) * 32 + (lane & 3) * 8 + (4 * hi + ((lane & 15) >> 2)) * 64;
 #pragma unroll
-    for (int s = 0; s < 5; ++s)
+    for (int s = 0; s < 5; ++s) {
+        f32x16 p; ATT_SCORES(s, p);
+#pragma unroll
+        for (int rr = 0; rr < 16; ++rr) { const float e = fexp2(p[rr] - mx); p[rr] = e; ls += e; }
 #pragma unroll
         for (int ks = 0; ks < 2; ++ks) {
-            u32x4 pw; pw.x = cvtpk(p[s][8 * ks + 0], p[s][8 * ks + 1]); pw.y = cvtpk(p[s][8 * ks + 2], p[s][8 * ks + 3]); pw.z = cvtpk(p[s][8 * ks + 4], p[s][8 * ks + 5]); pw.w = cvtpk(p[s][8 * ks + 6], p[s][8 * ks + 7]);
+            u32x4 pw; pw.x = cvtpk(p[8 * ks + 0], p[8 * ks + 1]); pw.y = cvtpk(p[8 * ks + 2], p[8 * ks + 3]); pw.z = cvtpk(p[8 * ks + 4], p[8 * ks + 5]); pw.w = cvtpk(p[8 * ks + 6], p[8 * ks + 7]);
             const bf16x8 pa = __builtin_bit_cast(bf16x8, pw);
             const LAS unsigned char* vrow = vb + (32 * (w + s) + 16 * ks) * 64;
 #pragma unroll
@@ -719,6 +695,10 @@
                 o[d0] = __builtin_amdgcn_mfma_f32_32x32x16_bf16(pa, vf, o[d0], 0, 0, 0);
             }
         }
+        __builtin_amdgcn_sched_barrier(0);
+    }
+#undef ATT_SCORES
+    ls += __shfl_xor(ls, 32);
     LAS float* wsf = (LAS float*)(lds + WS_OFF) + w * 64;
     if (hi == 0) wsf[r32] = ls;
     LDS_WAIT();
@@ -737,7 +717,6 @@
         *(u32x4*)(O + tok * 512 + h * 64 + ch * 8) = v;
     }
     if (hi == 0) LSE[qtok * 8 + h] = mx + __builtin_amdgcn_logf(ls);
-    B.end(bgr);
     LDS_WAIT();
     __syncthreads();
 }
@@ -866,45 +845,52 @@
         }
         LDS_WAIT();
     }
+    float* PREA = (float*)(ws + WS_PREA) + (size_t)l * NCHUNK * DR; float* PREH = CARRY;
+    float* GA_ = (float*)(ws + WS_GAGG) + (size_t)l * 3 * 16 * DR; float* GH_ = GA_ + 16 * DR; float* GC_ = GA_ + 32 * DR;
+    unsigned* ctr = (unsigned*)(ws + WS_CTL) + CW_RG;
+    const int grp = tk >> 4;
     VM_WAIT();
     __syncthreads();
     volatile LAS unsigned* flag = (volatile LAS unsigned*)(lds + MISC_OFF + 64);
     if (tid == 0) {
         __builtin_amdgcn_fence(__ATOMIC_RELEASE, "agent");
         asm volatile("s_waitcnt vmcnt(0)" ::: "memory");
-        const unsigned old = __hip_atomic_fetch_add((unsigned*)(ws + WS_CTL) + CW_RG + 64 * l, 1u, __ATOMIC_RELAXED, __HIP_MEMORY_SCOPE_AGENT);
-        const unsigned last = (old == (unsigned)(NCHUNK - 1)) ? 1u : 0u;
+        const unsigned old = __hip_atomic_fetch_add(ctr + 128 + 64 * (16 * l + grp), 1u, __ATOMIC_RELAXED, __HIP_MEMORY_SCOPE_AGENT);
+        const unsigned last = (old == 15u) ? 1u : 0u;
         if (last) { __builtin_amdgcn_fence(__ATOMIC_ACQUIRE, "agent"); asm volatile("s_waitcnt vmcnt(0)" ::: "memory"); }
         flag[0] = last;
     }
     LDS_WAIT();
     __syncthreads();
     if (flag[0]) {
-        const int cq = tid & 127, sg = tid >> 7;
-        const f32x4* pa = (const f32x4*)(AGGA + (size_t)(64 * sg) * DR) + cq; const f32x4* ph = (const f32x4*)(AGGH + (size_t)(64 * sg) * DR) + cq;
-        f32x4 A = {1.f, 1.f, 1.f, 1.f}, H = {0.f, 0.f, 0.f, 0.f};
-        for (int j0 = 0; j0 < 64; j0 += 8) {
-            f32x4 va[8], vh[8];
-#pragma unroll
-            for (int j = 0; j < 8; ++j) { va[j] = pa[(size_t)(j0 + j) * 128]; vh[j] = ph[(size_t)(j0 + j) * 128]; }
-#pragma unroll
-            for (int j = 0; j < 8; ++j) { H = vh[j] + va[j] * H; A = A * va[j]; }
-        }
-        LAS f32x4* xa = (LAS f32x4*)lds; LAS f32x4* xh = xa + 512;
-        xa[sg * 128 + cq] = A; xh[sg * 128 + cq] = H;
+        float va[16], vh[16];
+#pragma unroll
+        for (int j = 0; j < 16; ++j) { va[j] = AGGA[(size_t)(16 * grp + j) * DR + tid]; vh[j] = AGGH[(size_t)(16 * grp + j) * DR + tid]; }
+        float A = 1.f, H = 0.f;
+#pragma unroll
+        for (int j = 0; j < 16; ++j) { PREA[(size_t)(16 * grp + j) * DR + tid] = A; PREH[(size_t)(16 * grp + j) * DR + tid] = H; H = vh[j] + va[j] * H; A = A * va[j]; }
+        GA_[grp * DR + tid] = A; GH_[grp * DR + tid] = H;
+        VM_WAIT();
+        __syncthreads();
+        if (tid == 0) {
+            __builtin_amdgcn_fence(__ATOMIC_RELEASE, "agent");
+            asm volatile("s_waitcnt vmcnt(0)" ::: "memory");
+            const unsigned old = __hip_atomic_fetch_add(ctr + 64 * l, 1u, __ATOMIC_RELAXED, __HIP_MEMORY_SCOPE_AGENT);
+            const unsigned last = (old == 15u) ? 1u : 0u;
+            if (last) { __builtin_amdgcn_fence(__ATOMIC_ACQUIRE, "agent"); asm volatile("s_waitcnt vmcnt(0)" ::: "memory"); }
+            flag[1] = last;
+        }
         LDS_WAIT();
         __syncthreads();
-        f32x4 h = {0.f, 0.f, 0.f, 0.f};
-        for (int s2 = 0; s2 < sg; ++s2) h = xh[s2 * 128 + cq] + xa[s2 * 128 + cq] * h;
-        f32x4* pc = (f32x4*)(CARRY + (size_t)(64 * sg) * DR) + cq;
-        for (int j0 = 0; j0 < 64; j0 += 8) {
-            f32x4 va[8], vh[8];
-#pragma unroll
-            for (int j = 0; j < 8; ++j) { va[j] = pa[(size_t)(j0 + j) * 128]; vh[j] = ph[(size_t)(j0 + j) * 128]; }
-#pragma unroll
-            for (int j = 0; j < 8; ++j) { pc[(size_t)(j0 + j) * 128] = h; h = vh[j] + va[j] * h; }
-        }
-        if (sg == 3) *((f32x4*)(a.out + O_PH + (size_t)l * DR) + cq) = h;
+        if (flag[1]) {
+            float ga[16], gh[16];
+#pragma unroll
+            for (int j = 0; j < 16; ++j) { ga[j] = GA_[j * DR + tid]; gh[j] = GH_[j * DR + tid]; }
+            float h = 0.f;
+#pragma unroll
+            for (int j = 0; j < 16; ++j) { GC_[j * DR + tid] = h; h = gh[j] + ga[j] * h; }
+            a.out[O_PH + (size_t)l * DR + tid] = h;
+        }
     }
     __syncthreads();
 }
@@ -915,6 +901,7 @@
     const bf16_t* OG = (const bf16_t*)(ws + WS_OG); const float* LSE = (const float*)(ws + WS_LSE);
     const bf16_t* HL = (const bf16_t*)(ws + WS_HL); const bf16_t* CA = (const bf16_t*)(ws + WS_CA); const bf16_t* GY = (const bf16_t*)(ws + WS_GY);
     const float* CARRY = (const float*)(ws + WS_CARRY) + (size_t)l * rg::NCHUNK * DR;
+    const float* PREA = (const float*)(ws + WS_PREA) + (size_t)l * rg::NCHUNK * DR; const float* GC = (const float*)(ws + WS_GAGG) + (size_t)l * 3 * 16 * DR + 32 * DR;
     bf16_t* MIX = (bf16_t*)(ws + WS_MIX);
     const size_t gt = (size_t)wg * 512 + pg8::opaque_tid(), NGT = (size_t)nwg * 512;
     for (size_t it = gt; it < (size_t)MP * 128; it += NGT) {
@@ -945,8 +932,8 @@
             const int cg = grp - 64;
             const size_t off = (size_t)tok * 512 + cg * 8;
             const u32x4 hl = *(const u32x4*)(HL + off), ca = *(const u32x4*)(CA + off), gy = *(const u32x4*)(GY + off);
-            const float* cp = CARRY + (size_t)(tok >> 6) * DR + cg * 8;
-            const f32x4 c0 = *(const f32x4*)cp, c1 = *(const f32x4*)(cp + 4);
+            const float* ph_ = CARRY + (size_t)(tok >> 6) * DR + cg * 8; const float* pa_ = PREA + (size_t)(tok >> 6) * DR + cg * 8; const float* gc_ = GC + (size_t)(tok >> 10) * DR + cg * 8;
+            const f32x4 c0 = *(const f32x4*)ph_ + *(const f32x4*)pa_ * *(const f32x4*)gc_, c1 = *(const f32x4*)(ph_ + 4) + *(const f32x4*)(pa_ + 4) * *(const f32x4*)(gc_ + 4);
             u32x4 r;
 #pragma unroll
             for (int e = 0; e < 4; ++e) {
@@ -1161,7 +1148,7 @@
 #endif
 #define NREP(b) (((REPM >> (b)) & 1) ? 2 : 1)
 #define IN(k) phase_on(k)
-#define MAKE_BG(a) const cpy::Bg bg{a.in[2], a.in[3], a.out, (unsigned*)(a.ws + WS_CTL) + cpy::CW_COPYQ, lds}
+#define MAKE_BG(a) const cpy::Bg bg{a.in[2], a.in[3], a.out, lds}
 #if MK_ONE_LAUNCH
     { XcdBarrier b0 = xcd_barrier_post((unsigned*)((unsigned char*)kargs()->ws + WS_CTL) + CW_BAR, (volatile LAS unsigned*)(lds + MISC_OFF + 32)); (void)b0; }
 #define SEAM(k) do { if (IN(k) && IN((k) + 1)) { XcdBarrier b_; b_.bar = (unsigned*)((unsigned char*)kargs()->ws + WS_CTL) + CW_BAR; b_.x = xb_xcc_id(); b_.st = (volatile LAS unsigned*)(lds + MISC_OFF + 32); xcd_barrier(b_); } } while (0)
@@ -1183,7 +1170,7 @@
         EpiRes E{nullptr, nullptr, (const bf16_t*)(ws + WS_XBB), (bf16_t*)(ws + WS_XBA), (float*)(ws + WS_SSQP + (size_t)((LL) == 0 ? 2 : 4) * SSQP_STRIDE), MP, true}; \
         pg8::gemm_phase<EpiRes, PanelOrder, true, true>(lds, g, S, E); } while (0)
 
-    if (IN(0)) for (int rep_ = 0; rep_ < NREP(0); ++rep_) { LOAD_ARGS(a); MAKE_BG(a); bg.init(); phase_prologue(a, lds); SEAM(0); }
+    if (IN(0)) for (int rep_ = 0; rep_ < NREP(0); ++rep_) { LOAD_ARGS(a); MAKE_BG(a); phase_prologue(a, lds); SEAM(0); }
 #ifdef DBG_EXTRA_BARRIERS
     for (int eb_ = 0; eb_ < DBG_EXTRA_BARRIERS; ++eb_) { SEAM(0); }
 #endif
@@ -1216,12 +1203,14 @@
                 for (int r2_ = 0; r2_ < NREP(8); ++r2_) for (int t = bid; t < rg::NCHUNK; t += Gp) rg::task(lds, a, l, t);
                 if (l == 0 && bid >= 64 && bid < 64 + NB) srglru_task(lds, a, l, bid - 64);
                 __syncthreads();
+                cpy::Bg::Regs bgr; bg.prime(bgr);
                 for (int r2_ = 0; r2_ < NREP(10); ++r2_) for (int u = bid; u < 1536; u += Gp) {
                     const int g = u >> 9, rem = u & 511, h = rem & 7, rj = rem >> 3;
                     const int dsh = 2 * g, bpc = 64 >> dsh, r = rj / bpc, jb = rj % bpc;
                     att::unit(lds, (const bf16_t*)(ws + WS_Q), (const bf16_t*)(ws + WS_K), (const bf16_t*)(ws + WS_V),
-                              (bf16_t*)(ws + WS_OG + (size_t)g * OG_STRIDE), (float*)(ws + WS_LSE) + (size_t)g * MP * 8, dsh, r, jb, h, bg);
+                              (bf16_t*)(ws + WS_OG + (size_t)g * OG_STRIDE), (float*)(ws + WS_LSE) + (size_t)g * MP * 8, dsh, r, jb, h, bg, bgr);
                 }
+                bg.end(bgr);
                 __syncthreads();
                 if (l == 0) for (int r2_ = 0; r2_ < NREP(11); ++r2_) for (int t = bid; t < NB * NH; t += Gp) sat::task(lds, a, l, t >> 3, t & 7);
             }
```
